# Kernel optimization log

Measured on AMD Instinct MI355X. Metric: run time of the kernel, lower is better.

The kernel has to match this reference:

```python
"""Hybrid streaming encoder trunk, one inference step for two request groups sharing weights.

Each of DEPTH post-norm (DeepNorm) layers: x <- LN(alpha*x + Mix(x)); x <- LN(alpha*x + MLP(x)).
Mix = parallel head groups reading the same input through ONE combined input projection whose columns
are partitioned among: multi-head latent attention (6 heads, chunk-causal), an S5 complex-diagonal SSM
(16 channel groups x 16 channels, 64-dim state each) and RWKV-7 time mixing (6 heads x 64); the three
group outputs (384 | 256 | 384 = D_MIX) are concatenated into ONE output projection.
MLP = squared-ReLU, hidden 4*D_MODEL.

Inputs:
  x_prompt        (BATCH, SEQ, D_MODEL)          first SEQ frames of new streams, positions 0..SEQ-1
  x_sample        (DEC_BATCH, DEC_SEQ, D_MODEL)  next frames of running streams, positions PAST_LEN..
  cache_mla_ckv   (DEPTH, DEC_BATCH, PAST_LEN, KV_RANK)   RMS-normalised compressed KV latent
  cache_mla_krope (DEPTH, DEC_BATCH, PAST_LEN, ROPE_DIM)  rotated decoupled rotary key (shared by heads)
  state_s5        (DEPTH, DEC_BATCH, S5_GROUPS, S5_STATE, 2)   complex SSM state as (re, im)
  state_rwkv      (DEPTH, DEC_BATCH, RWKV_HEADS, RWKV_HEAD, RWKV_HEAD)  wkv matrix state [value, key]
  state_rwkv_shift(DEPTH, DEC_BATCH, 1, RWKV_PROJ)  last projected RWKV row (token shift buffer)
  weights: leading DEPTH axis.
Output tuple:
  y_prompt (BATCH, SEQ, D_MODEL), y_sample (DEC_BATCH, DEC_SEQ, D_MODEL),
  new_ckv_p (DEPTH, BATCH, SEQ, KV_RANK), new_krope_p (DEPTH, BATCH, SEQ, ROPE_DIM),
  new_s5_p (DEPTH, BATCH, S5_GROUPS, S5_STATE, 2), new_rwkv_p (DEPTH, BATCH, RWKV_HEADS, RWKV_HEAD, RWKV_HEAD),
  new_shift_p (DEPTH, BATCH, 1, RWKV_PROJ),
  new_ckv_s (DEPTH, DEC_BATCH, DEC_SEQ, KV_RANK), new_krope_s (DEPTH, DEC_BATCH, DEC_SEQ, ROPE_DIM),
  new_s5_s (DEPTH, DEC_BATCH, S5_GROUPS, S5_STATE, 2), new_rwkv_s (DEPTH, DEC_BATCH, RWKV_HEADS, RWKV_HEAD, RWKV_HEAD),
  new_shift_s (DEPTH, DEC_BATCH, 1, RWKV_PROJ)
"""
import math
import jax, jax.numpy as jnp
from jax import lax

D_MODEL = 1024
BATCH = 8
SEQ = 8192
DEPTH = 2
DEC_BATCH = 16
DEC_SEQ = 32
PAST_LEN = 4096

F32 = jnp.float32
CHUNK = 64
Q_BLOCK = 128
D_MIX = D_MODEL
MLA_HEADS = 6
NOPE_DIM = 64
ROPE_DIM = 32
V_DIM = 64
Q_RANK = 256
KV_RANK = 128
ROPE_BASE = 10000.0
MLA_W = MLA_HEADS * V_DIM
MLA_SCALE = (NOPE_DIM + ROPE_DIM) ** -0.5
MLA_PROJ = Q_RANK + KV_RANK + ROPE_DIM
S5_GROUP_CH = 16
S5_W = 256
S5_GROUPS = S5_W // S5_GROUP_CH
S5_STATE = 64
RWKV_HEADS = 6
RWKV_HEAD = 64
RWKV_W = RWKV_HEADS * RWKV_HEAD
DECAY_LORA = 32
AAA_LORA = 32
GATE_LORA = 64
RWKV_PROJ = 3 * RWKV_W + DECAY_LORA + AAA_LORA + GATE_LORA
RWKV_SPLITS = (RWKV_W, 2 * RWKV_W, 3 * RWKV_W, 3 * RWKV_W + DECAY_LORA, 3 * RWKV_W + DECAY_LORA + AAA_LORA)
N_IN = MLA_PROJ + S5_W + RWKV_PROJ
IN_SPLITS = (Q_RANK, Q_RANK + KV_RANK, MLA_PROJ, MLA_PROJ + S5_W)
D_FF = 4 * D_MODEL
ALPHA = (2 * DEPTH) ** 0.25
BETA = (8 * DEPTH) ** -0.25
LN_EPS = 1e-5
RMS_EPS = 1e-6
GN_EPS = 64e-5
NEG_INF = -1e30


def layer_norm(x, g, b):
    xf = x.astype(F32)
    mu = jnp.mean(xf, -1, keepdims=True)
    var = jnp.mean(jnp.square(xf - mu), -1, keepdims=True)
    return ((xf - mu) * lax.rsqrt(var + LN_EPS) * g.astype(F32) + b.astype(F32)).astype(x.dtype)


def rms_norm(x, g):
    xf = x.astype(F32)
    inv = lax.rsqrt(jnp.mean(jnp.square(xf), -1, keepdims=True) + RMS_EPS)
    return (xf * inv * g.astype(F32)).astype(x.dtype)


def rope_tables(pos):
    inv_freq = ROPE_BASE ** (-jnp.arange(0, ROPE_DIM, 2, dtype=F32) / ROPE_DIM)
    ang = pos.astype(F32)[:, None] * inv_freq[None, :]
    ang = jnp.concatenate([ang, ang], -1)
    return jnp.cos(ang), jnp.sin(ang)


def apply_rope(x, cos, sin):
    shape = (1, cos.shape[0]) + (1,) * (x.ndim - 3) + (ROPE_DIM,)
    c, s = cos.reshape(shape), sin.reshape(shape)
    xf = x.astype(F32)
    x1, x2 = jnp.split(xf, 2, axis=-1)
    return (xf * c + jnp.concatenate([-x2, x1], -1) * s).astype(x.dtype)


def mla_scores(q_nope, q_rope, k_nope, k_rope):
    s = jnp.einsum('bqhd,bkhd->bhqk', q_nope, k_nope) + jnp.einsum('bqhr,bkr->bhqk', q_rope, k_rope)
    return s.astype(F32) * MLA_SCALE


def attend(s, v, mask=None):
    if mask is not None:
        s = jnp.where(mask, s, NEG_INF)
    p = jax.nn.softmax(s, axis=-1).astype(v.dtype)
    return jnp.einsum('bhqk,bkhd->bqhd', p, v)


def mla_prompt_attention(q_nope, q_rope, k_nope, k_rope, v):
    b, s = q_nope.shape[:2]
    key_chunk = jnp.arange(s) // CHUNK

    def query_block(i):
        start = i * Q_BLOCK
        qn = lax.dynamic_slice_in_dim(q_nope, start, Q_BLOCK, axis=1)
        qr = lax.dynamic_slice_in_dim(q_rope, start, Q_BLOCK, axis=1)
        q_chunk = (start + jnp.arange(Q_BLOCK)) // CHUNK
        mask = key_chunk[None, :] <= q_chunk[:, None]
        return attend(mla_scores(qn, qr, k_nope, k_rope), v, mask)

    out = lax.map(query_block, jnp.arange(s // Q_BLOCK))
    return jnp.swapaxes(out, 0, 1).reshape(b, s, MLA_W)


def mla_mixer(q_lat, kv_lat, k_rope_raw, pos, ckv_past, krope_past, prm):
    b, t = q_lat.shape[:2]
    cos, sin = rope_tables(pos)
    q = (rms_norm(q_lat, prm['q_norm_g']) @ prm['w_qb']).reshape(b, t, MLA_HEADS, NOPE_DIM + ROPE_DIM)
    q_nope = q[..., :NOPE_DIM]
    q_rope = apply_rope(q[..., NOPE_DIM:], cos, sin)
    ckv = rms_norm(kv_lat, prm['kv_norm_g'])
    krope = apply_rope(k_rope_raw, cos, sin)
    if ckv_past is None:
        ckv_all, krope_all = ckv, krope
    else:
        ckv_all = jnp.concatenate([ckv_past.astype(ckv.dtype), ckv], 1)
        krope_all = jnp.concatenate([krope_past.astype(krope.dtype), krope], 1)
    kv = (ckv_all @ prm['w_kvb']).reshape(b, ckv_all.shape[1], MLA_HEADS, NOPE_DIM + V_DIM)
    k_nope, v = kv[..., :NOPE_DIM], kv[..., NOPE_DIM:]
    if ckv_past is None:
        out = mla_prompt_attention(q_nope, q_rope, k_nope, krope_all, v)
    else:
        out = attend(mla_scores(q_nope, q_rope, k_nope, krope_all), v).reshape(b, t, MLA_W)
    return out, ckv, krope


def s5_discretize(prm):
    lam = lax.complex(prm['lam_re'].astype(F32), prm['lam_im'].astype(F32))
    dt = jnp.exp(prm['log_dt'].astype(F32))[:, None]
    lam_bar = jnp.exp(lam * dt)
    b = lax.complex(prm['b_re'].astype(F32), prm['b_im'].astype(F32))
    b_bar = ((lam_bar - 1.0) / lam)[..., None] * b
    c = lax.complex(prm['c_re'].astype(F32), prm['c_im'].astype(F32))
    return lam_bar, b_bar, c


def _linear_recurrence_combine(e1, e2):
    a1, b1 = e1
    a2, b2 = e2
    return a1 * a2, a2 * b1 + b2


def s5_block(u_blk, x0, lam_bar, b_bar, c):
    bu = jnp.einsum('gpc,btgc->btgp', b_bar, u_blk.astype(jnp.complex64))
    a = jnp.broadcast_to(lam_bar, bu.shape)
    a_cum, xs = lax.associative_scan(_linear_recurrence_combine, (a, bu), axis=1)
    xs = xs + a_cum * x0[:, None]
    y = jnp.einsum('gcp,btgp->btgc', c, xs).real
    return y, xs[:, -1]


def s5_mixer(u, x0, block_len, prm):
    b, t = u.shape[:2]
    lam_bar, b_bar, c = s5_discretize(prm)
    uf = u.astype(F32)
    ub = jnp.swapaxes(uf.reshape(b, t // block_len, block_len, S5_GROUPS, S5_GROUP_CH), 0, 1)

    def step(state, u_blk):
        y, state = s5_block(u_blk, state, lam_bar, b_bar, c)
        return state, y

    x_last, ys = lax.scan(step, x0, ub)
    y = jnp.swapaxes(ys, 0, 1).reshape(b, t, S5_W) + prm['s5_d'].astype(F32) * uf
    z = jax.nn.gelu(y)
    out = z * jax.nn.sigmoid(z @ prm['w_glu'].astype(F32) + prm['b_glu'].astype(F32))
    return out.astype(u.dtype), jnp.stack([x_last.real, x_last.imag], -1)


def rwkv_scan(r, w, k, v, kk, a, s0):
    xs = tuple(jnp.moveaxis(z.astype(F32), 1, 0) for z in (r, w, k, v, kk, a))

    def step(S, inp):
        r_t, w_t, k_t, v_t, kk_t, a_t = inp
        sa = jnp.einsum('bhij,bhj->bhi', S, -kk_t)
        S = (S * w_t[:, :, None, :] + sa[..., None] * (kk_t * a_t)[:, :, None, :]
             + v_t[..., None] * k_t[:, :, None, :])
        return S, jnp.einsum('bhij,bhj->bhi', S, r_t)

    s_last, ys = lax.scan(step, s0.astype(F32), xs)
    return jnp.moveaxis(ys, 0, 1), s_last


def rwkv_mixer(p, shift0, s0, prm):
    b, t = p.shape[:2]
    heads = (RWKV_HEADS, RWKV_HEAD)
    prev = jnp.concatenate([shift0.astype(p.dtype), p[:, :-1]], 1)
    ps = (p + (prev - p) * prm['mu_shift']).astype(F32)
    r, k, v, wd, ad, gd = jnp.split(ps, RWKV_SPLITS, axis=-1)
    w_log = -jax.nn.softplus(-(prm['w0'] + jnp.tanh(wd) @ prm['w_w2'])) - 0.5
    decay = jnp.exp(-jnp.exp(w_log))
    a = jax.nn.sigmoid(prm['a0'] + ad @ prm['w_a2'])
    g = jax.nn.sigmoid(gd) @ prm['w_g2']
    hs = lambda z: z.reshape(b, t, RWKV_HEADS, RWKV_HEAD)
    r, k, v, decay, a = hs(r), hs(k), hs(v), hs(decay), hs(a)
    kk = k * prm['k_k'].reshape(heads)
    kk = kk / jnp.maximum(jnp.linalg.norm(kk, axis=-1, keepdims=True), 1e-12)
    k = k * (1.0 + (a - 1.0) * prm['k_a'].reshape(heads))
    y, s_last = rwkv_scan(r, decay, k, v, kk, a, s0)
    mu = jnp.mean(y, -1, keepdims=True)
    var = jnp.mean(jnp.square(y - mu), -1, keepdims=True)
    y = ((y - mu) * lax.rsqrt(var + GN_EPS)).reshape(b, t, RWKV_W) * prm['gn_g'] + prm['gn_b']
    bonus = jnp.sum(r * k * prm['r_k'], -1, keepdims=True) * v
    y = (y + bonus.reshape(b, t, RWKV_W)) * g
    return y.astype(p.dtype), s_last, p[:, -1:]


def trunk_layer(x, pos, ckv_past, krope_past, s5_x0, rwkv_s0, shift0, s5_block_len, prm):
    proj = x @ prm['w_in']
    q_lat, kv_lat, k_rope_raw, u, p_rwkv = jnp.split(proj, IN_SPLITS, axis=-1)
    mla_out, ckv, krope = mla_mixer(q_lat, kv_lat, k_rope_raw, pos, ckv_past, krope_past, prm)
    s5_out, s5_state = s5_mixer(u, s5_x0, s5_block_len, prm)
    rwkv_out, rwkv_state, shift = rwkv_mixer(p_rwkv, shift0, rwkv_s0, prm)
    merged = jnp.concatenate([mla_out.astype(x.dtype), s5_out.astype(x.dtype), rwkv_out.astype(x.dtype)], -1)
    x = layer_norm(ALPHA * x + merged @ prm['w_out'], prm['ln1_g'], prm['ln1_b'])
    hidden = jnp.square(jax.nn.relu(x @ prm['w_up']))
    x = layer_norm(ALPHA * x + hidden @ prm['w_down'], prm['ln2_g'], prm['ln2_b'])
    return x, ckv, krope, s5_state, rwkv_state, shift


def setup_inputs(seed: int = 0) -> dict:
    key = jax.random.key(seed)
    ks = iter(jax.random.split(key, 64))

    def nrm(shape, scale):
        return scale * jax.random.normal(next(ks), shape, F32)

    def unif(shape, lo, hi):
        return jax.random.uniform(next(ks), shape, F32, lo, hi)

    L = DEPTH
    G, P, GC = S5_GROUPS, S5_STATE, S5_GROUP_CH
    H, N = RWKV_HEADS, RWKV_HEAD
    return {
        'x_prompt': nrm((BATCH, SEQ, D_MODEL), 1.0),
        'x_sample': nrm((DEC_BATCH, DEC_SEQ, D_MODEL), 1.0),
        'cache_mla_ckv': nrm((L, DEC_BATCH, PAST_LEN, KV_RANK), 1.0),
        'cache_mla_krope': nrm((L, DEC_BATCH, PAST_LEN, ROPE_DIM), 1.0),
        'state_s5': nrm((L, DEC_BATCH, G, P, 2), 0.1),
        'state_rwkv': nrm((L, DEC_BATCH, H, N, N), 0.3),
        'state_rwkv_shift': nrm((L, DEC_BATCH, 1, RWKV_PROJ), 1.0),
        'w_in': nrm((L, D_MODEL, N_IN), D_MODEL ** -0.5),
        'q_norm_g': 1.0 + nrm((L, Q_RANK), 0.02),
        'w_qb': nrm((L, Q_RANK, MLA_HEADS * (NOPE_DIM + ROPE_DIM)), Q_RANK ** -0.5),
        'kv_norm_g': 1.0 + nrm((L, KV_RANK), 0.02),
        'w_kvb': nrm((L, KV_RANK, MLA_HEADS * (NOPE_DIM + V_DIM)), KV_RANK ** -0.5),
        'lam_re': -0.5 + nrm((L, G, P), 0.01),
        'lam_im': math.pi * jnp.arange(P, dtype=F32) + nrm((L, G, P), 0.01),
        'log_dt': unif((L, G), math.log(1e-3), math.log(1e-1)),
        'b_re': nrm((L, G, P, GC), (0.5 / GC) ** 0.5),
        'b_im': nrm((L, G, P, GC), (0.5 / GC) ** 0.5),
        'c_re': nrm((L, G, GC, P), P ** -0.5),
        'c_im': nrm((L, G, GC, P), P ** -0.5),
        's5_d': nrm((L, S5_W), 1.0),
        'w_glu': nrm((L, S5_W, S5_W), S5_W ** -0.5),
        'b_glu': nrm((L, S5_W), 0.02),
        'mu_shift': unif((L, RWKV_PROJ), 0.0, 1.0),
        'w0': unif((L, RWKV_W), -6.0, 1.0),
        'w_w2': nrm((L, DECAY_LORA, RWKV_W), 0.1 * DECAY_LORA ** -0.5),
        'a0': nrm((L, RWKV_W), 0.5),
        'w_a2': nrm((L, AAA_LORA, RWKV_W), 0.1 * AAA_LORA ** -0.5),
        'w_g2': nrm((L, GATE_LORA, RWKV_W), GATE_LORA ** -0.5),
        'k_k': 0.85 + nrm((L, RWKV_W), 0.05),
        'k_a': 1.0 + nrm((L, RWKV_W), 0.05),
        'r_k': nrm((L, H, N), 0.1),
        'gn_g': 1.0 + nrm((L, RWKV_W), 0.02),
        'gn_b': nrm((L, RWKV_W), 0.02),
        'w_out': nrm((L, D_MIX, D_MODEL), BETA * D_MIX ** -0.5),
        'ln1_g': 1.0 + nrm((L, D_MODEL), 0.02),
        'ln1_b': nrm((L, D_MODEL), 0.02),
        'w_up': nrm((L, D_MODEL, D_FF), D_MODEL ** -0.5),
        'w_down': nrm((L, D_FF, D_MODEL), BETA * D_FF ** -0.5),
        'ln2_g': 1.0 + nrm((L, D_MODEL), 0.02),
        'ln2_b': nrm((L, D_MODEL), 0.02),
    }


def reference(x_prompt, x_sample, cache_mla_ckv, cache_mla_krope, state_s5, state_rwkv, state_rwkv_shift,
              w_in, q_norm_g, w_qb, kv_norm_g, w_kvb, lam_re, lam_im, log_dt, b_re, b_im, c_re, c_im,
              s5_d, w_glu, b_glu, mu_shift, w0, w_w2, a0, w_a2, w_g2, k_k, k_a, r_k, gn_g, gn_b,
              w_out, ln1_g, ln1_b, w_up, w_down, ln2_g, ln2_b):
    bp, sp = x_prompt.shape[:2]
    ts = x_sample.shape[1]
    past = cache_mla_ckv.shape[2]
    pos_p = jnp.arange(sp)
    pos_s = past + jnp.arange(ts)
    s5_zero = jnp.zeros((bp, S5_GROUPS, S5_STATE), jnp.complex64)
    rwkv_zero = jnp.zeros((bp, RWKV_HEADS, RWKV_HEAD, RWKV_HEAD), F32)
    shift_zero = jnp.zeros((bp, 1, RWKV_PROJ), x_prompt.dtype)

    xp, xs = x_prompt, x_sample
    ckv_p, krope_p, s5_p, rwkv_p, shift_p = [], [], [], [], []
    ckv_s, krope_s, s5_s, rwkv_s, shift_s = [], [], [], [], []
    for l in range(DEPTH):
        prm = dict(w_in=w_in[l], q_norm_g=q_norm_g[l], w_qb=w_qb[l], kv_norm_g=kv_norm_g[l], w_kvb=w_kvb[l],
                   lam_re=lam_re[l], lam_im=lam_im[l], log_dt=log_dt[l], b_re=b_re[l], b_im=b_im[l],
                   c_re=c_re[l], c_im=c_im[l], s5_d=s5_d[l], w_glu=w_glu[l], b_glu=b_glu[l],
                   mu_shift=mu_shift[l], w0=w0[l], w_w2=w_w2[l], a0=a0[l], w_a2=w_a2[l], w_g2=w_g2[l],
                   k_k=k_k[l], k_a=k_a[l], r_k=r_k[l], gn_g=gn_g[l], gn_b=gn_b[l], w_out=w_out[l],
                   ln1_g=ln1_g[l], ln1_b=ln1_b[l], w_up=w_up[l], w_down=w_down[l], ln2_g=ln2_g[l], ln2_b=ln2_b[l])
        xp, c1, k1, s1, r1, h1 = trunk_layer(xp, pos_p, None, None, s5_zero, rwkv_zero, shift_zero, CHUNK, prm)
        ckv_p.append(c1); krope_p.append(k1); s5_p.append(s1); rwkv_p.append(r1); shift_p.append(h1)
        s5_x0 = lax.complex(state_s5[l, ..., 0].astype(F32), state_s5[l, ..., 1].astype(F32))
        xs, c2, k2, s2, r2, h2 = trunk_layer(xs, pos_s, cache_mla_ckv[l], cache_mla_krope[l], s5_x0,
                                             state_rwkv[l], state_rwkv_shift[l], ts, prm)
        ckv_s.append(c2); krope_s.append(k2); s5_s.append(s2); rwkv_s.append(r2); shift_s.append(h2)

    return (xp, xs,
            jnp.stack(ckv_p), jnp.stack(krope_p), jnp.stack(s5_p), jnp.stack(rwkv_p), jnp.stack(shift_p),
            jnp.stack(ckv_s), jnp.stack(krope_s), jnp.stack(s5_s), jnp.stack(rwkv_s), jnp.stack(shift_s))
```

## Files before the change

kernel.hip:

```cpp
#include <hip/hip_runtime.h>
#include <hip/hip_cooperative_groups.h>
#include <stdint.h>
#include <cstdio>
namespace cg = cooperative_groups;

#ifndef MULTI
#define MULTI 0
#endif

#ifdef NO_SCAN
#define U_SCAN(x) do{}while(0)
#else
#define U_SCAN(x) x
#endif
#ifdef NO_S5
#define U_S5(x) do{}while(0)
#else
#define U_S5(x) x
#endif
#ifdef NO_AS
#define U_AS(x) do{}while(0)
#else
#define U_AS(x) x
#endif
#ifdef NO_AP
#define U_AP(x) do{}while(0)
#else
#define U_AP(x) x
#endif
#ifdef NO_RP
#define U_RP(x) do{}while(0)
#else
#define U_RP(x) x
#endif
#ifdef NO_GEMM
#define U_GEMM(x) do{}while(0)
#else
#define U_GEMM(x) x
#endif
#ifdef NO_INIT
#define U_INIT(x) do{}while(0)
#else
#define U_INIT(x) x
#endif
#ifdef NO_CC
#define U_CC(x) do{}while(0)
#else
#define U_CC(x) x
#endif
#define DI __device__ __forceinline__
typedef unsigned short bfu;
using bf16x8 = __attribute__((ext_vector_type(8))) short;
using s16x4  = __attribute__((ext_vector_type(4))) short;
using f32x4  = __attribute__((ext_vector_type(4))) float;
using f32x16 = __attribute__((ext_vector_type(16))) float;

constexpr int NT = 512;
constexpr int MP = 65536, MS = 512, SP = 8192, TS = 32, SKP = 4160, SKS = 4128;
constexpr float ALPHA = 1.4142135623730951f;
constexpr float QSCALE = 0.10206207261596575f * 1.4426950408889634f;
constexpr size_t MiB = 1048576;

constexpr size_t LW_WIN = 0;
constexpr size_t LW_WQB = LW_WIN + (size_t)2048 * 1024 * 2;
constexpr size_t LW_WKV = LW_WQB + 768 * 256 * 2;
constexpr size_t LW_WGLU = LW_WKV + 768 * 128 * 2;
constexpr size_t LW_WOUT = LW_WGLU + 256 * 256 * 2;
constexpr size_t LW_WUP = LW_WOUT + 1024 * 1024 * 2;
constexpr size_t LW_WDN = LW_WUP + (size_t)4096 * 1024 * 2;
constexpr size_t LW_STRIDE = 23 * MiB;
constexpr size_t OFF_X = 46 * MiB;
constexpr size_t OFF_XS = 174 * MiB;
constexpr size_t OFF_TAB = 175 * MiB;
constexpr size_t OFF_CTL = 176 * MiB;
constexpr size_t OFF_SS = 177 * MiB;
constexpr size_t OFF_P = 233 * MiB;
constexpr size_t S_QL = OFF_SS;
constexpr size_t S_KVL = S_QL + 512 * 256 * 2;
constexpr size_t S_U = S_KVL + 512 * 160 * 2;
constexpr size_t S_PR = S_U + 512 * 256 * 2;
constexpr size_t S_Q = S_PR + 512 * 1280 * 2;
constexpr size_t S_QABS = S_Q + 512 * 576 * 2;
constexpr size_t S_RW = S_QABS + 16 * 6 * 32 * 160 * 2;
constexpr size_t S_G = S_RW + 16 * 6 * 32 * 384 * 2;
constexpr size_t S_BON = S_G + 512 * 384 * 2;
constexpr size_t S_Y = S_BON + 512 * 6 * 4;
constexpr size_t S_MERGED = S_Y + 512 * 384 * 2;
constexpr size_t S_Z = S_MERGED + 512 * 1024 * 2;
constexpr size_t S_HID = S_Z + 512 * 1024 * 4;
constexpr size_t S_KCAT = S_HID + 512 * 4096 * 2;
constexpr size_t S_VT = S_KCAT + (size_t)16 * SKP * 160 * 2;
constexpr size_t S_END = S_VT + (size_t)16 * 128 * SKP * 2;
static_assert(S_END <= OFF_P, "sample scratch overflow");
constexpr size_t P_QL = OFF_P;
constexpr size_t P_KVL = OFF_P + 32 * MiB;
constexpr size_t P_PR = OFF_P + 52 * MiB;
constexpr size_t P_U = OFF_P + 212 * MiB;
constexpr size_t P_Q = OFF_P + 244 * MiB;
constexpr size_t P_KB = OFF_P + 316 * MiB;
constexpr size_t P_VT = OFF_P + 388 * MiB;
constexpr size_t P_RW = OFF_P + 436 * MiB;
constexpr size_t P_G = OFF_P + 724 * MiB;
constexpr size_t P_BON = OFF_P + 772 * MiB;
constexpr size_t P_MERGED = OFF_P;
constexpr size_t P_Y = OFF_P + 128 * MiB;
constexpr size_t P_Z1 = OFF_P + 212 * MiB;
constexpr size_t P_HID = OFF_P;
constexpr size_t P_Z2 = OFF_P + 512 * MiB;
constexpr size_t WS_NEED = OFF_P + 774 * MiB;

constexpr size_t O_YP = 0;
constexpr size_t O_YS = 67108864;
constexpr size_t O_CKVP = O_YS + 524288;
constexpr size_t O_KRP = O_CKVP + 16777216;
constexpr size_t O_S5P = O_KRP + 4194304;
constexpr size_t O_RWP = O_S5P + 32768;
constexpr size_t O_SHP = O_RWP + 393216;
constexpr size_t O_CKVS = O_SHP + 20480;
constexpr size_t O_KRS = O_CKVS + 131072;
constexpr size_t O_S5S = O_KRS + 32768;
constexpr size_t O_RWS = O_S5S + 65536;
constexpr size_t O_SHS = O_RWS + 786432;

enum { I_XP = 0, I_XS, I_CCKV, I_CKR, I_SS5, I_SRW, I_SSH, I_WIN, I_QG, I_WQB, I_KVG, I_WKVB, I_LRE, I_LIM, I_LDT, I_BRE, I_BIM,
       I_CRE, I_CIM, I_S5D, I_WGLU, I_BGLU, I_MU, I_W0, I_WW2, I_A0, I_WA2, I_WG2, I_KK, I_KA, I_RK, I_GNG, I_GNB, I_WOUT,
       I_LN1G, I_LN1B, I_WUP, I_WDN, I_LN2G, I_LN2B };

struct Params { const float* in[40]; float* out; char* ws; int wave; int pad_; };
DI int opaque0() { int z; asm volatile("s_mov_b32 %0, 0" : "=s"(z)); return z; }
DI int lane_id() { return (int)__builtin_amdgcn_mbcnt_hi(~0u, __builtin_amdgcn_mbcnt_lo(~0u, 0u)); }
DI int ltid(const Params& p) { return p.wave * 64 + lane_id(); }
DI Params relaunder(const Params& p) {
  Params q; const int z = opaque0();
  _Pragma("unroll") for (int i = 0; i < 40; ++i) q.in[i] = p.in[i] + z;
  q.out = p.out + z; q.ws = p.ws + z; q.wave = p.wave + z; q.pad_ = 0; return q;
}


constexpr int SHM_MAIN = 131072;
constexpr int SHM_BYTES = SHM_MAIN + 2048;

DI float bf2f(bfu x) { return __uint_as_float(((unsigned)x) << 16); }
DI bfu f2bf(float f) { __bf16 b = (__bf16)f; return __builtin_bit_cast(unsigned short, b); }
DI unsigned pack2(float a, float b) { return (unsigned)f2bf(a) | ((unsigned)f2bf(b) << 16); }
DI float wave_sum(float v) { for (int o = 32; o > 0; o >>= 1) v += __shfl_xor(v, o); return v; }
template <int CTRL> DI float dppf(float x) { return __int_as_float(__builtin_amdgcn_update_dpp(0, __float_as_int(x), CTRL, 0xF, 0xF, false)); }
DI float allred16(float x) { x += dppf<0x128>(x); x += dppf<0x124>(x); x += dppf<0x122>(x); x += dppf<0x121>(x); return x; }
DI float sigmoidf_(float x) { return 1.f / (1.f + __expf(-x)); }
DI float tanhf_(float x) { return 1.f - 2.f / (__expf(2.f * x) + 1.f); }
DI int crow(int reg, int h) { return (reg & 3) + 8 * (reg >> 2) + 4 * h; }

DI void tr_weight(const float* src, int K, int N, int Np, const float* scale, bfu* dst, char* shm, const int tid) {
  float* tile = (float*)shm;
  const int ntk = K / 64, ntn = Np / 64;
  for (int t = blockIdx.x; t < ntk * ntn; t += gridDim.x) {
    const int k0 = (t % ntk) * 64, n0 = (t / ntk) * 64;
    for (int e = tid; e < 4096; e += NT) {
      int r = e >> 6, c = e & 63;
      float v = 0.f;
      if (n0 + c < N) { v = src[(long)(k0 + r) * N + n0 + c]; if (scale) v *= scale[k0 + r]; }
      tile[r * 65 + c] = v;
    }
    __syncthreads();
    for (int e = tid; e < 4096; e += NT) {
      int rn = e >> 6, ck = e & 63;
      dst[(long)(n0 + rn) * K + k0 + ck] = f2bf(tile[ck * 65 + rn]);
    }
    __syncthreads();
  }
}

DI void phase_init(const Params& pin, char* shm) {
  const Params p = relaunder(pin);
  const int tid = ltid(p);
  const long gtid = (long)blockIdx.x * NT + tid, gsz = (long)gridDim.x * NT;
  if (blockIdx.x == 0) for (int i = tid; i < 1024; i += NT) ((unsigned*)(p.ws + OFF_CTL))[i] = 0u;
  float2* tab = (float2*)(p.ws + OFF_TAB);
  for (long i = gtid; i < 8192 * 16; i += gsz) {
    int pos = (int)(i >> 4), k = (int)(i & 15);
    const float inv = exp2f(-(float)k * 0.8304820237218406f);
    const float ang = (float)pos * inv;
    const float s = sinf(ang), c = cosf(ang);
    tab[i] = make_float2(c, s);
  }
  for (int l = 0; l < 2; ++l) {
    char* wb = p.ws + l * LW_STRIDE;
    tr_weight(p.in[I_WIN] + (size_t)l * 1024 * 1952, 1024, 1952, 2048, nullptr, (bfu*)(wb + LW_WIN), shm, tid);
    tr_weight(p.in[I_WQB] + (size_t)l * 256 * 576, 256, 576, 768, p.in[I_QG] + l * 256, (bfu*)(wb + LW_WQB), shm, tid);
    tr_weight(p.in[I_WKVB] + (size_t)l * 128 * 768, 128, 768, 768, p.in[I_KVG] + l * 128, (bfu*)(wb + LW_WKV), shm, tid);
    tr_weight(p.in[I_WGLU] + (size_t)l * 256 * 256, 256, 256, 256, nullptr, (bfu*)(wb + LW_WGLU), shm, tid);
    tr_weight(p.in[I_WOUT] + (size_t)l * 1024 * 1024, 1024, 1024, 1024, nullptr, (bfu*)(wb + LW_WOUT), shm, tid);
    tr_weight(p.in[I_WUP] + (size_t)l * 1024 * 4096, 1024, 4096, 4096, nullptr, (bfu*)(wb + LW_WUP), shm, tid);
    tr_weight(p.in[I_WDN] + (size_t)l * 4096 * 1024, 4096, 1024, 1024, nullptr, (bfu*)(wb + LW_WDN), shm, tid);
  }
  {
    const float4* xp = (const float4*)p.in[I_XP]; uint2* X = (uint2*)(p.ws + OFF_X);
    for (long i = gtid; i < (long)MP * 256; i += gsz) { float4 v = xp[i]; X[i] = make_uint2(pack2(v.x, v.y), pack2(v.z, v.w)); }
    const float4* xs = (const float4*)p.in[I_XS]; uint2* XS = (uint2*)(p.ws + OFF_XS);
    for (long i = gtid; i < (long)MS * 256; i += gsz) { float4 v = xs[i]; XS[i] = make_uint2(pack2(v.x, v.y), pack2(v.z, v.w)); }
  }
}

constexpr int BM = 256, BK = 64, HALF = 128, NXCD = 8, WGM = 8, HT = HALF * BK;
DI int lds_byte(int r, int c) {
  int st = (r >> 4) * 2 + (c >> 5), rr = r & 15, cc = c & 31, ob = rr * 64 + cc * 2;
  return st * 1024 + (ob ^ (((ob >> 9) & 1) << 5));
}
DI void stage_rc(int b, int& R, int& C) {
  int st = b / 1024, sb = b % 1024, swz = sb ^ (((sb >> 9) & 1) << 5);
  R = (st >> 1) * 16 + swz / 64; C = (st & 1) * 32 + (swz % 64) / 2;
}
enum { K_PROJ = 0, K_Q, K_KV, K_GLU, K_RES1, K_UP, K_RES2 };
struct Job { const bfu* A; const bfu* Bt; int lda, ldb, M, N, K, kind, samp; };

DI void gemm_tile(const bfu* A, const bfu* Bt, const int lda, const int ldb, const int K, const int brow, const int bcol,
                  bfu* shm, f32x4 (&acc)[2][2][4][2], const int tidg) {
#define SA(b, h) (shm + ((b) * 2 + (h)) * HT)
#define SB(b, h) (shm + (4 + (b) * 2 + (h)) * HT)
#define STAGE(P, BASE, LD, OFF, br, kt) do { const char* _gb = (const char*)((BASE) + ((long)(br) * (LD) + (long)(kt) * BK)); \
    asm volatile("" : "+s"(_gb)); \
    _Pragma("unroll") for (int _i = 0; _i < 2; ++_i) { \
      __builtin_amdgcn_global_load_lds((const unsigned*)(_gb + (long)_i * 128 * (LD) + OFF), \
        (__attribute__((address_space(3))) unsigned*)((char*)(P) + wv1024 + _i * 8192), 16, 0, 0); } } while (0)
#define LDA(dst, b, h) _Pragma("unroll") for (int m = 0; m < 4; ++m) _Pragma("unroll") for (int k = 0; k < 2; ++k) \
    dst[m][k] = *reinterpret_cast<const bf16x8*>((const char*)SA(b, h) + la + (m * 2048 + k * 1024))
#define LDB(dst, b, h) _Pragma("unroll") for (int n = 0; n < 2; ++n) _Pragma("unroll") for (int k = 0; k < 2; ++k) \
    dst[n][k] = *reinterpret_cast<const bf16x8*>((const char*)SB(b, h) + lb + (n * 2048 + k * 1024))
#define MMA(ai, bj, At, Bx) do { __builtin_amdgcn_s_setprio(1); \
    _Pragma("unroll") for (int m = 0; m < 4; ++m) _Pragma("unroll") for (int n = 0; n < 2; ++n) _Pragma("unroll") for (int k = 0; k < 2; ++k) \
      acc[ai][bj][m][n] = __builtin_amdgcn_mfma_f32_16x16x32_bf16(At[m][k], Bx[n][k], acc[ai][bj][m][n], 0, 0, 0); \
    __builtin_amdgcn_s_setprio(0); } while (0)
#define WAIT_V(n) asm volatile("s_waitcnt vmcnt(" #n ")" ::: "memory")
#define WAIT_L(n) asm volatile("s_waitcnt lgkmcnt(" #n ")" ::: "memory")
#define BAR __builtin_amdgcn_s_barrier()
#define SCHED __builtin_amdgcn_sched_barrier(0)
  const int tb16 = tidg * 16;
  const int wv1024 = __builtin_amdgcn_readfirstlane(tidg >> 6) * 1024;
  const int wid = tidg >> 6, lane = tidg & 63, wr = wid >> 2, wc = wid & 3, fr = lane & 15, fq = lane >> 4;
  _Pragma("unroll") for (int a = 0; a < 2; ++a) _Pragma("unroll") for (int b = 0; b < 2; ++b) _Pragma("unroll") for (int m = 0; m < 4; ++m) _Pragma("unroll") for (int n = 0; n < 2; ++n) acc[a][b][m][n] = f32x4{0.f, 0.f, 0.f, 0.f};
  bf16x8 At[4][2], B0[2][2], B1[2][2];
  const int nt = K / BK;
  unsigned aoff, boff;
  { int _r, _c; stage_rc(tb16, _r, _c); aoff = (unsigned)(_r * lda + _c) * 2u; boff = (unsigned)(_r * ldb + _c) * 2u; }
  const int sw_ = (fr * 64 + fq * 16) ^ ((((fr * 64 + fq * 16) >> 9) & 1) << 5);
  const int la = wr * 8192 + sw_, lb = wc * 4096 + sw_;
  STAGE(SB(0, 0), Bt, ldb, boff, bcol, 0); STAGE(SA(0, 0), A, lda, aoff, brow, 0);
  STAGE(SB(0, 1), Bt, ldb, boff, bcol + HALF, 0); STAGE(SA(0, 1), A, lda, aoff, brow + HALF, 0);
  if (wr == 1) BAR;
  WAIT_V(4); BAR;
  STAGE(SB(1, 0), Bt, ldb, boff, bcol, 1); STAGE(SA(1, 0), A, lda, aoff, brow, 1); STAGE(SB(1, 1), Bt, ldb, boff, bcol + HALF, 1);
  WAIT_V(6); BAR;
  for (int t = 0; t < nt - 2; t += 2) {
    LDB(B0, 0, 0); SCHED; LDA(At, 0, 0); STAGE(SA(1, 1), A, lda, aoff, brow + HALF, t + 1);
    WAIT_L(8); BAR; WAIT_L(0); MMA(0, 0, At, B0); BAR; SCHED;
    LDB(B1, 0, 1); STAGE(SB(0, 0), Bt, ldb, boff, bcol, t + 2);
    BAR; WAIT_L(0); MMA(0, 1, At, B1); BAR;
    LDA(At, 0, 1); STAGE(SA(0, 0), A, lda, aoff, brow, t + 2);
    BAR; WAIT_L(0); MMA(1, 0, At, B0); BAR; SCHED;
    STAGE(SB(0, 1), Bt, ldb, boff, bcol + HALF, t + 2);
    WAIT_V(6); BAR; MMA(1, 1, At, B1); BAR;
    LDB(B0, 1, 0); SCHED; LDA(At, 1, 0); STAGE(SA(0, 1), A, lda, aoff, brow + HALF, t + 2);
    WAIT_L(8); BAR; WAIT_L(0); MMA(0, 0, At, B0); BAR; SCHED;
    LDB(B1, 1, 1); STAGE(SB(1, 0), Bt, ldb, boff, bcol, t + 3);
    BAR; WAIT_L(0); MMA(0, 1, At, B1); BAR;
    LDA(At, 1, 1); STAGE(SA(1, 0), A, lda, aoff, brow, t + 3);
    BAR; WAIT_L(0); MMA(1, 0, At, B0); BAR; SCHED;
    STAGE(SB(1, 1), Bt, ldb, boff, bcol + HALF, t + 3);
    WAIT_V(6); BAR; MMA(1, 1, At, B1); BAR;
  }
  { LDB(B0, 0, 0); LDA(At, 0, 0); STAGE(SA(1, 1), A, lda, aoff, brow + HALF, nt - 1);
    BAR; WAIT_L(0); MMA(0, 0, At, B0); BAR;
    LDB(B1, 0, 1); BAR; WAIT_L(0); MMA(0, 1, At, B1); BAR;
    LDA(At, 0, 1); WAIT_V(4); BAR; WAIT_L(0); MMA(1, 0, At, B0); MMA(1, 1, At, B1); BAR; }
  { LDB(B0, 1, 0); LDA(At, 1, 0); WAIT_V(2); BAR; WAIT_L(0); MMA(0, 0, At, B0); BAR;
    LDB(B1, 1, 1); WAIT_V(0); BAR; WAIT_L(0); MMA(0, 1, At, B1); BAR;
    LDA(At, 1, 1); BAR; WAIT_L(0); MMA(1, 0, At, B0); MMA(1, 1, At, B1); BAR; }
  if (wr == 0) BAR;
}

template <class F>
DI void epi_loop(f32x4 (&acc)[2][2][4][2], int wr, int wc, int fq, F f) {
  _Pragma("unroll") for (int ai = 0; ai < 2; ++ai) _Pragma("unroll") for (int bj = 0; bj < 2; ++bj) _Pragma("unroll") for (int m = 0; m < 4; ++m)
    f(ai * 128 + wr * 64 + m * 16 + fq * 4, bj * 128 + wc * 32, acc[ai][bj][m][0], acc[ai][bj][m][1]);
}

DI void gemm_epilogue(const Params& pin, const Job& jb, int layer, int brow, int bcol, f32x4 (&acc)[2][2][4][2], const float* rs) {
  const Params p = relaunder(pin);
  const int tide = ltid(p);
  const int wid = tide >> 6, lane = tide & 63, wr = wid >> 2, wc = wid & 3, fr = lane & 15, fq = lane >> 4;
  const int samp = jb.samp, T = samp ? TS : SP, kind = jb.kind;
  char* ws = p.ws;
  if (kind == K_PROJ) {
    bfu* QL = (bfu*)(ws + (samp ? S_QL : P_QL)); bfu* KVL = (bfu*)(ws + (samp ? S_KVL : P_KVL));
    bfu* U = (bfu*)(ws + (samp ? S_U : P_U)); bfu* PR = (bfu*)(ws + (samp ? S_PR : P_PR));
    float* osh = p.out + (samp ? O_SHS : O_SHP) + (size_t)layer * (samp ? 16 : 8) * 1280;
    epi_loop(acc, wr, wc, fq, [&](int rl, int cbl, const f32x4& v0, const f32x4& v1) {
      const int r0 = brow + rl;
      _Pragma("unroll") for (int n = 0; n < 2; ++n) {
        const f32x4 v = n ? v1 : v0;
        const int c = bcol + cbl + n * 16 + fr;
        bfu* dst; int ld, cc;
        if (c < 256) { dst = QL; ld = 256; cc = c; }
        else if (c < 416) { dst = KVL; ld = 160; cc = c - 256; }
        else if (c < 672) { dst = U; ld = 256; cc = c - 416; }
        else { dst = PR; ld = 1280; cc = c - 672; }
        if (c < 1952) {
          _Pragma("unroll") for (int j = 0; j < 4; ++j) dst[(long)(r0 + j) * ld + cc] = f2bf(v[j]);
          if (c >= 672) {
            _Pragma("unroll") for (int j = 0; j < 4; ++j) { const int r = r0 + j; if ((r % T) == T - 1) osh[(size_t)(r / T) * 1280 + (c - 672)] = v[j]; }
          }
        }
      }
    });
  } else if (kind == K_KV) {
    bfu* KB = (bfu*)(ws + P_KB); bfu* VT = (bfu*)(ws + P_VT);
    epi_loop(acc, wr, wc, fq, [&](int rl, int cbl, const f32x4& v0, const f32x4& v1) {
      const int r0 = brow + rl; const int b = r0 / SP, t0 = r0 % SP;
      const float s0 = rs[rl], s1 = rs[rl + 1], s2 = rs[rl + 2], s3 = rs[rl + 3];
      _Pragma("unroll") for (int n = 0; n < 2; ++n) {
        const f32x4 v = n ? v1 : v0;
        const int c = bcol + cbl + n * 16 + fr; const int h = c >> 7, w = c & 127;
        if (w < 64) {
          bfu* kp = KB + ((long)(b * 6 + h) * SP + t0) * 96 + w;
          kp[0] = f2bf(v[0] * s0); kp[96] = f2bf(v[1] * s1); kp[192] = f2bf(v[2] * s2); kp[288] = f2bf(v[3] * s3);
        } else {
          *(uint2*)(VT + ((long)(b * 6 + h) * 64 + (w - 64)) * SP + t0) = make_uint2(pack2(v[0] * s0, v[1] * s1), pack2(v[2] * s2, v[3] * s3));
        }
      }
    });
  } else if (kind == K_GLU) {
    const bfu* U = (const bfu*)(ws + (samp ? S_U : P_U)); bfu* MG = (bfu*)(ws + (samp ? S_MERGED : P_MERGED));
    const float* bgl = p.in[I_BGLU] + layer * 256;
    epi_loop(acc, wr, wc, fq, [&](int rl, int cbl, const f32x4& v0, const f32x4& v1) {
      const int r0 = brow + rl;
      _Pragma("unroll") for (int n = 0; n < 2; ++n) {
        const f32x4 v = n ? v1 : v0;
        const int c = bcol + cbl + n * 16 + fr; const float bg = bgl[c];
        _Pragma("unroll") for (int j = 0; j < 4; ++j) { const long r = r0 + j; const float z = bf2f(U[r * 256 + c]);
          MG[r * 1024 + 384 + c] = f2bf(z * sigmoidf_(v[j] + bg)); }
      }
    });
  } else if (kind == K_RES1 || kind == K_RES2) {
    float* Z = (float*)(ws + (samp ? S_Z : (kind == K_RES1 ? P_Z1 : P_Z2)));
    const bfu* X = (const bfu*)(ws + (samp ? OFF_XS : OFF_X));
    epi_loop(acc, wr, wc, fq, [&](int rl, int cbl, const f32x4& v0, const f32x4& v1) {
      const int r0 = brow + rl;
      _Pragma("unroll") for (int n = 0; n < 2; ++n) {
        const f32x4 v = n ? v1 : v0;
        const int c = bcol + cbl + n * 16 + fr;
        _Pragma("unroll") for (int j = 0; j < 4; ++j) { const long r = r0 + j; Z[r * 1024 + c] = ALPHA * bf2f(X[r * 1024 + c]) + v[j]; }
      }
    });
  } else if (kind == K_UP) {
    bfu* H = (bfu*)(ws + (samp ? S_HID : P_HID));
    epi_loop(acc, wr, wc, fq, [&](int rl, int cbl, const f32x4& v0, const f32x4& v1) {
      const int r0 = brow + rl;
      _Pragma("unroll") for (int n = 0; n < 2; ++n) {
        const f32x4 v = n ? v1 : v0;
        const int c = bcol + cbl + n * 16 + fr;
        _Pragma("unroll") for (int j = 0; j < 4; ++j) { const long r = r0 + j; const float x = fmaxf(v[j], 0.f); H[r * 4096 + c] = f2bf(x * x); }
      }
    });
  } else {
    bfu* Q = (bfu*)(ws + (samp ? S_Q : P_Q));
    const float2* tab = (const float2*)(ws + OFF_TAB);
    epi_loop(acc, wr, wc, fq, [&](int rl, int cbl, const f32x4& v0, const f32x4& v1) {
      const int r0 = brow + rl; const int cb = bcol + cbl;
      if (cb < 576) {
        const bool rope = (cb % 96) == 64;
        _Pragma("unroll") for (int j = 0; j < 4; ++j) {
          const int r = r0 + j; const float s = rs[rl + j];
          float a = v0[j] * s, b = v1[j] * s;
          if (rope) { const int pos = (r % T) + (samp ? 4096 : 0); const float2 cs = tab[pos * 16 + fr];
            const float a2 = a * cs.x - b * cs.y, b2 = b * cs.x + a * cs.y; a = a2; b = b2; }
          Q[(long)r * 576 + cb + fr] = f2bf(a); Q[(long)r * 576 + cb + 16 + fr] = f2bf(b);
        }
      }
    });
  }
}

DI Job get_job(const Params& pin, int kind, int layer, int samp) {
  const Params p = relaunder(pin);
  char* ws = p.ws; char* wb = ws + layer * LW_STRIDE;
  Job j; j.kind = kind; j.samp = samp; j.M = samp ? MS : MP;
  switch (kind) {
    case K_PROJ: j.A = (const bfu*)(ws + (samp ? OFF_XS : OFF_X)); j.lda = 1024; j.Bt = (const bfu*)(wb + LW_WIN); j.ldb = 1024; j.N = 2048; j.K = 1024; break;
    case K_Q: j.A = (const bfu*)(ws + (samp ? S_QL : P_QL)); j.lda = 256; j.Bt = (const bfu*)(wb + LW_WQB); j.ldb = 256; j.N = 768; j.K = 256; break;
    case K_KV: j.A = (const bfu*)(ws + P_KVL); j.lda = 160; j.Bt = (const bfu*)(wb + LW_WKV); j.ldb = 128; j.N = 768; j.K = 128; break;
    case K_GLU: j.A = (const bfu*)(ws + (samp ? S_U : P_U)); j.lda = 256; j.Bt = (const bfu*)(wb + LW_WGLU); j.ldb = 256; j.N = 256; j.K = 256; break;
    case K_RES1: j.A = (const bfu*)(ws + (samp ? S_MERGED : P_MERGED)); j.lda = 1024; j.Bt = (const bfu*)(wb + LW_WOUT); j.ldb = 1024; j.N = 1024; j.K = 1024; break;
    case K_UP: j.A = (const bfu*)(ws + (samp ? OFF_XS : OFF_X)); j.lda = 1024; j.Bt = (const bfu*)(wb + LW_WUP); j.ldb = 1024; j.N = 4096; j.K = 1024; break;
    default: j.A = (const bfu*)(ws + (samp ? S_HID : P_HID)); j.lda = 4096; j.Bt = (const bfu*)(wb + LW_WDN); j.ldb = 4096; j.N = 1024; j.K = 4096; break;
  }
  return j;
}

DI void gemm_do_tile(const Params& pin, const Job& jb, int layer, int wgid, char* shm) {
  const Params p = relaunder(pin);
  const int nM = jb.M / BM, nN = jb.N / BM, nwg = nM * nN;
  { int q = nwg / NXCD, r = nwg % NXCD, xcd = wgid % NXCD, off = wgid / NXCD;
    wgid = (xcd < r ? xcd * (q + 1) : r * (q + 1) + (xcd - r) * q) + off; }
  const int nig = WGM * nN, gid = wgid / nig, fm = gid * WGM, gsz = min(nM - fm, WGM);
  const int pm = fm + ((wgid % nig) % gsz), pn = (wgid % nig) / gsz, brow = pm * BM, bcol = pn * BM;
  f32x4 acc[2][2][4][2];
  gemm_tile(jb.A, jb.Bt, jb.lda, jb.ldb, jb.K, brow, bcol, (bfu*)shm, acc, ltid(p));
  float* rs = (float*)(shm + SHM_MAIN);
  if (jb.kind == K_Q || jb.kind == K_KV) {
    const int tid = ltid(p), row = tid >> 1, half = tid & 1, kh = jb.K / 2;
    const bfu* ap = jb.A + (long)(brow + row) * jb.lda + half * kh;
    float ss = 0.f;
    for (int i = 0; i < kh; i += 8) { uint4 u = *(const uint4*)(ap + i);
      unsigned w[4] = {u.x, u.y, u.z, u.w};
      _Pragma("unroll") for (int k = 0; k < 4; ++k) { float a = bf2f(w[k] & 0xffff), b = bf2f(w[k] >> 16); ss += a * a + b * b; } }
    ss += __shfl_xor(ss, 1);
    float inv = rsqrtf(ss / (float)jb.K + 1e-6f);
    if (jb.kind == K_Q) inv *= QSCALE;
    if (half == 0) rs[row] = inv;
  }
  __syncthreads();
  gemm_epilogue(p, jb, layer, brow, bcol, acc, rs);
  __syncthreads();
}

DI void ln_rows(const Params& pin, int layer, int which  , int final_) {
  const Params p = relaunder(pin);
  const int tidw = ltid(p); const int wave = tidw >> 6, lane = tidw & 63;
  const float* g = p.in[which ? I_LN2G : I_LN1G] + layer * 1024;
  const float* bta = p.in[which ? I_LN2B : I_LN1B] + layer * 1024;
  for (int row = blockIdx.x * 8 + wave; row < MP + MS; row += gridDim.x * 8) {
    const int samp = row >= MP; const long r = samp ? row - MP : row;
    const float* Z = (const float*)(p.ws + (samp ? S_Z : (which ? P_Z2 : P_Z1))) + r * 1024;
    float4 v[4]; float s = 0.f;
    _Pragma("unroll") for (int k = 0; k < 4; ++k) { v[k] = *(const float4*)(Z + k * 256 + lane * 4); s += v[k].x + v[k].y + v[k].z + v[k].w; }
    const float mu = wave_sum(s) * (1.f / 1024);
    float q = 0.f;
    _Pragma("unroll") for (int k = 0; k < 4; ++k) { float a = v[k].x - mu, b = v[k].y - mu, c = v[k].z - mu, d = v[k].w - mu; q += a * a + b * b + c * c + d * d; }
    const float rstd = rsqrtf(wave_sum(q) * (1.f / 1024) + 1e-5f);
    bfu* X = (bfu*)(p.ws + (samp ? OFF_XS : OFF_X)) + r * 1024;
    float* O = p.out + (samp ? O_YS : O_YP) + r * 1024;
    _Pragma("unroll") for (int k = 0; k < 4; ++k) {
      const int c = k * 256 + lane * 4;
      float4 gg = *(const float4*)(g + c), bb = *(const float4*)(bta + c);
      float o0 = (v[k].x - mu) * rstd * gg.x + bb.x, o1 = (v[k].y - mu) * rstd * gg.y + bb.y;
      float o2 = (v[k].z - mu) * rstd * gg.z + bb.z, o3 = (v[k].w - mu) * rstd * gg.w + bb.w;
      if (final_) *(float4*)(O + c) = make_float4(o0, o1, o2, o3);
      else *(uint2*)(X + c) = make_uint2(pack2(o0, o1), pack2(o2, o3));
    }
  }
}

DI void mla_prep_unit(const Params& pin, int layer, int samp, int unit) {
  const Params p = relaunder(pin);
  const int tidw = ltid(p); const int wave = tidw >> 6, lane = tidw & 63;
  const int T = samp ? TS : SP;
  const bfu* KVL = (const bfu*)(p.ws + (samp ? S_KVL : P_KVL));
  const float2* tab = (const float2*)(p.ws + OFF_TAB);
  const float g0 = p.in[I_KVG][layer * 128 + 2 * lane], g1 = p.in[I_KVG][layer * 128 + 2 * lane + 1];
  for (int i = 0; i < 8; ++i) {
    const int r = unit * 64 + i * 8 + wave; const int b = r / T, t = r % T;
    unsigned pr = *(const unsigned*)(KVL + (long)r * 160 + lane * 2);
    float x0 = bf2f(pr & 0xffff), x1 = bf2f(pr >> 16);
    float ss = wave_sum(x0 * x0 + x1 * x1);
    float inv = rsqrtf(ss * (1.f / 128) + 1e-6f);
    float c0 = x0 * inv * g0, c1 = x1 * inv * g1;
    if (!samp) {
      *(float2*)(p.out + O_CKVP + ((size_t)(layer * 8 + b) * SP + t) * 128 + 2 * lane) = make_float2(c0, c1);
    } else {
      *(float2*)(p.out + O_CKVS + ((size_t)(layer * 16 + b) * TS + t) * 128 + 2 * lane) = make_float2(c0, c1);
      bfu* KC = (bfu*)(p.ws + S_KCAT); bfu* VT = (bfu*)(p.ws + S_VT);
      *(unsigned*)(KC + ((long)b * SKP + 4096 + t) * 160 + 2 * lane) = pack2(c0, c1);
      VT[((long)b * 128 + 2 * lane) * SKP + 4096 + t] = f2bf(c0);
      VT[((long)b * 128 + 2 * lane + 1) * SKP + 4096 + t] = f2bf(c1);
    }
    if (lane < 16) {
      float xa = bf2f(KVL[(long)r * 160 + 128 + lane]), xb = bf2f(KVL[(long)r * 160 + 144 + lane]);
      const int pos = t + (samp ? 4096 : 0);
      float2 cs = tab[pos * 16 + lane];
      float o1 = xa * cs.x - xb * cs.y, o2 = xb * cs.x + xa * cs.y;
      if (!samp) {
        float* o = p.out + O_KRP + ((size_t)(layer * 8 + b) * SP + t) * 32; o[lane] = o1; o[lane + 16] = o2;
        bfu* KB = (bfu*)(p.ws + P_KB);
        for (int h = 0; h < 6; ++h) { bfu* kr = KB + ((long)(b * 6 + h) * SP + t) * 96 + 64; kr[lane] = f2bf(o1); kr[lane + 16] = f2bf(o2); }
      } else {
        float* o = p.out + O_KRS + ((size_t)(layer * 16 + b) * TS + t) * 32; o[lane] = o1; o[lane + 16] = o2;
        bfu* kr = (bfu*)(p.ws + S_KCAT) + ((long)b * SKP + 4096 + t) * 160 + 128; kr[lane] = f2bf(o1); kr[lane + 16] = f2bf(o2);
      }
    }
  }
}

DI void cache_conv_unit(const Params& pin, int layer, int unit, char* shm) {
  const Params p = relaunder(pin);
  const int tid = ltid(p), b = unit >> 6, t0 = (unit & 63) * 64;
  const float* ck = p.in[I_CCKV] + ((size_t)(layer * 16 + b) * 4096 + t0) * 128;
  const float* kr = p.in[I_CKR] + ((size_t)(layer * 16 + b) * 4096 + t0) * 32;
  bfu* KC = (bfu*)(p.ws + S_KCAT) + ((long)b * SKP + t0) * 160; bfu* VT = (bfu*)(p.ws + S_VT) + (long)b * 128 * SKP + t0;
  bfu* tl = (bfu*)shm;
  _Pragma("unroll") for (int i = 0; i < 4; ++i) { int e = tid + i * NT, tok = e >> 5, c4 = (e & 31) * 4;
    float4 v = *(const float4*)(ck + tok * 128 + c4);
    *(uint2*)(KC + (long)tok * 160 + c4) = make_uint2(pack2(v.x, v.y), pack2(v.z, v.w));
    tl[(c4 + 0) * 72 + tok] = f2bf(v.x); tl[(c4 + 1) * 72 + tok] = f2bf(v.y); tl[(c4 + 2) * 72 + tok] = f2bf(v.z); tl[(c4 + 3) * 72 + tok] = f2bf(v.w); }
  _Pragma("unroll") for (int i = 0; i < 4; ++i) { int e = tid + i * NT, tok = e >> 5, c = e & 31; KC[(long)tok * 160 + 128 + c] = f2bf(kr[tok * 32 + c]); }
  __syncthreads();
  _Pragma("unroll") for (int i = 0; i < 2; ++i) { int e = tid + i * NT, c = e >> 3, part = e & 7;
    *(uint4*)(VT + (long)c * SKP + part * 8) = *(const uint4*)(tl + c * 72 + part * 8); }
  __syncthreads();
}

DI void rwkv_prep_unit(const Params& pin, int layer, int samp, int unit, char* shm) {
  const Params p = relaunder(pin);
  const int tid = ltid(p), wave = tid >> 6, lane = tid & 63;
  const int T = samp ? TS : SP; const int r0 = unit * 32, b = r0 / T, t0 = r0 % T;
  const bfu* PR = (const bfu*)(p.ws + (samp ? S_PR : P_PR));
  const float* mu = p.in[I_MU] + layer * 1280;
  const float* sh0 = samp ? p.in[I_SSH] + (size_t)(layer * 16 + b) * 1280 : nullptr;
  float* lor = (float*)shm;
  for (int e = tid; e < 4096; e += NT) {
    const int tk = e >> 7, c = e & 127, col = 1152 + c;
    float cur = bf2f(PR[(long)(r0 + tk) * 1280 + col]);
    float prev = (t0 + tk == 0) ? (sh0 ? sh0[col] : 0.f) : bf2f(PR[(long)(r0 + tk - 1) * 1280 + col]);
    float ps = cur + (prev - cur) * mu[col];
    lor[e] = (c < 32) ? tanhf_(ps) : (c < 64 ? ps : sigmoidf_(ps));
  }
  __syncthreads();
  if (wave < 6) {
    const int h = wave, c = h * 64 + lane;
    bfu* RW = (bfu*)(p.ws + (samp ? S_RW : P_RW)); bfu* G = (bfu*)(p.ws + (samp ? S_G : P_G)); float* BON = (float*)(p.ws + (samp ? S_BON : P_BON));
    {
      float ww[32], wa[32];
      const float* W2 = p.in[I_WW2] + (size_t)layer * 32 * 384, *A2 = p.in[I_WA2] + (size_t)layer * 32 * 384;
      _Pragma("unroll") for (int k = 0; k < 32; ++k) { ww[k] = W2[k * 384 + c]; wa[k] = A2[k * 384 + c]; }
      const float w0 = p.in[I_W0][layer * 384 + c], a0 = p.in[I_A0][layer * 384 + c], kkc = p.in[I_KK][layer * 384 + c],
                  kac = p.in[I_KA][layer * 384 + c], rkc = p.in[I_RK][layer * 384 + c];
      const float mur = mu[c], muk = mu[384 + c], muv = mu[768 + c];
      float pr_, pk_, pv_;
      if (t0 == 0) { pr_ = sh0 ? sh0[c] : 0.f; pk_ = sh0 ? sh0[384 + c] : 0.f; pv_ = sh0 ? sh0[768 + c] : 0.f; }
      else { const bfu* q = PR + (long)(r0 - 1) * 1280; pr_ = bf2f(q[c]); pk_ = bf2f(q[384 + c]); pv_ = bf2f(q[768 + c]); }
      for (int tk = 0; tk < 32; ++tk) {
        const float* lr = lor + tk * 128;
        float accw = w0, acca = a0;
        _Pragma("unroll") for (int k = 0; k < 32; k += 4) { float4 x = *(const float4*)(lr + k);
          accw += x.x * ww[k] + x.y * ww[k + 1] + x.z * ww[k + 2] + x.w * ww[k + 3]; }
        _Pragma("unroll") for (int k = 0; k < 32; k += 4) { float4 x = *(const float4*)(lr + 32 + k);
          acca += x.x * wa[k] + x.y * wa[k + 1] + x.z * wa[k + 2] + x.w * wa[k + 3]; }
        const bfu* q = PR + (long)(r0 + tk) * 1280;
        const float cr = bf2f(q[c]), ck = bf2f(q[384 + c]), cv = bf2f(q[768 + c]);
        const float r = cr + (pr_ - cr) * mur, k = ck + (pk_ - ck) * muk, v = cv + (pv_ - cv) * muv;
        pr_ = cr; pk_ = ck; pv_ = cv;
        const float z = -accw;
        const float sp = fmaxf(z, 0.f) + __logf(1.f + __expf(-fabsf(z)));
        const float wlog = -sp - 0.5f;
        const float e = __expf(wlog);
        const float d = 1.f - __expf(-e);
        const float a = sigmoidf_(acca);
        const float kkr = k * kkc;
        const float n2 = wave_sum(kkr * kkr);
        const float kk = kkr / fmaxf(sqrtf(n2), 1e-12f);
        const float k2 = k * (1.f + (a - 1.f) * kac);
        const float bon = wave_sum(r * k2 * rkc);
        const long tok = (long)(b * 6 + h) * T + t0 + tk;
        bfu* o = RW + tok * 384;
        o[lane] = f2bf(d); o[64 + lane] = f2bf(k2); o[128 + lane] = f2bf(kk); o[192 + lane] = f2bf(-kk * a); o[256 + lane] = f2bf(r); o[320 + lane] = f2bf(v);
        if (lane == 0) BON[(long)(r0 + tk) * 6 + h] = bon;
      }
    }
    {
      float wg[64];
      const float* G2 = p.in[I_WG2] + (size_t)layer * 64 * 384;
      _Pragma("unroll") for (int k = 0; k < 64; ++k) wg[k] = G2[k * 384 + c];
      for (int tk = 0; tk < 32; ++tk) {
        const float* lr = lor + tk * 128;
        float accg = 0.f;
        _Pragma("unroll") for (int k = 0; k < 64; k += 4) { float4 x = *(const float4*)(lr + 64 + k);
          accg += x.x * wg[k] + x.y * wg[k + 1] + x.z * wg[k + 2] + x.w * wg[k + 3]; }
        G[(long)(r0 + tk) * 384 + c] = f2bf(accg);
      }
    }
  }
  __syncthreads();
}

DI void rwkv_scan_unit(const Params& pin, int layer, int samp, int unit, char* shm) {
  const Params p = relaunder(pin);
  const int tid = ltid(p), wave = tid >> 6, lane = tid & 63, rg = lane >> 4, cgi = lane & 15;
  const int T = samp ? TS : SP; const int b = unit / 6, h = unit % 6;
  const int row0 = wave * 8 + rg * 2, col0 = cgi * 4;
  const bfu* RW = (const bfu*)(p.ws + (samp ? S_RW : P_RW)) + (long)unit * T * 384;
  bfu* Y = (bfu*)(p.ws + (samp ? S_Y : P_Y)) + (long)b * T * 384 + h * 64;
  float S[2][4];
  if (samp) { const float* s0 = p.in[I_SRW] + ((size_t)(layer * 16 + b) * 6 + h) * 4096;
    _Pragma("unroll") for (int rr = 0; rr < 2; ++rr) { float4 v = *(const float4*)(s0 + (row0 + rr) * 64 + col0); S[rr][0] = v.x; S[rr][1] = v.y; S[rr][2] = v.z; S[rr][3] = v.w; } }
  else { _Pragma("unroll") for (int rr = 0; rr < 2; ++rr) _Pragma("unroll") for (int c = 0; c < 4; ++c) S[rr][c] = 0.f; }
  const int nch = T / 32;
  uint4 st[3];
  _Pragma("unroll") for (int i = 0; i < 3; ++i) st[i] = *(const uint4*)(RW + (long)(tid + i * NT) * 8);
  for (int ch = 0; ch < nch; ++ch) {
    float* L = (float*)(shm + (ch & 1) * 49152);
    _Pragma("unroll") for (int i = 0; i < 3; ++i) { const unsigned w[4] = {st[i].x, st[i].y, st[i].z, st[i].w}; float* d = L + (tid + i * NT) * 8;
      *(float4*)d = make_float4(bf2f(w[0] & 0xffff), bf2f(w[0] >> 16), bf2f(w[1] & 0xffff), bf2f(w[1] >> 16));
      *(float4*)(d + 4) = make_float4(bf2f(w[2] & 0xffff), bf2f(w[2] >> 16), bf2f(w[3] & 0xffff), bf2f(w[3] >> 16)); }
    __syncthreads();
    if (ch + 1 < nch) _Pragma("unroll") for (int i = 0; i < 3; ++i) st[i] = *(const uint4*)(RW + (long)(ch + 1) * 32 * 384 + (long)(tid + i * NT) * 8);
    for (int s = 0; s < 32; ++s) {
      const float* q = L + s * 384;
      const float4 d4 = *(const float4*)(q + col0), k4 = *(const float4*)(q + 64 + col0), kk4 = *(const float4*)(q + 128 + col0),
                   ka4 = *(const float4*)(q + 192 + col0), r4 = *(const float4*)(q + 256 + col0);
      const float2 v2 = *(const float2*)(q + 320 + row0);
      const float w0 = 1.f - d4.x, w1 = 1.f - d4.y, w2 = 1.f - d4.z, w3 = 1.f - d4.w;
      float yv[2];
      _Pragma("unroll") for (int rr = 0; rr < 2; ++rr) {
        const float vv = rr ? v2.y : v2.x;
        float sa = S[rr][0] * kk4.x + S[rr][1] * kk4.y + S[rr][2] * kk4.z + S[rr][3] * kk4.w;
        const float b0 = S[rr][0] * w0 + vv * k4.x, b1 = S[rr][1] * w1 + vv * k4.y, b2 = S[rr][2] * w2 + vv * k4.z, b3 = S[rr][3] * w3 + vv * k4.w;
        sa = allred16(sa);
        S[rr][0] = b0 + sa * ka4.x; S[rr][1] = b1 + sa * ka4.y; S[rr][2] = b2 + sa * ka4.z; S[rr][3] = b3 + sa * ka4.w;
        float y = S[rr][0] * r4.x + S[rr][1] * r4.y + S[rr][2] * r4.z + S[rr][3] * r4.w;
        yv[rr] = allred16(y);
      }
      if (cgi == 0) *(unsigned*)(Y + (long)(ch * 32 + s) * 384 + row0) = pack2(yv[0], yv[1]);
    }
  }
  float* so = p.out + (samp ? O_RWS : O_RWP) + ((size_t)(layer * (samp ? 16 : 8) + b) * 6 + h) * 4096;
  _Pragma("unroll") for (int rr = 0; rr < 2; ++rr) *(float4*)(so + (row0 + rr) * 64 + col0) = make_float4(S[rr][0], S[rr][1], S[rr][2], S[rr][3]);
  __syncthreads();
}

DI void s5_unit(const Params& pin, int layer, int samp, int unit, char* shm) {
  const Params p = relaunder(pin);
  const int tid = ltid(p), wave = tid >> 6, lane = tid & 63;
  const int T = samp ? TS : SP; const int b = unit >> 1, g = (unit & 1) * 8 + wave;
  const int gp = (layer * 16 + g) * 64 + lane;
  const float lre = p.in[I_LRE][gp], lim = p.in[I_LIM][gp];
  const float dt = expf(p.in[I_LDT][layer * 16 + g]);
  const float ang = lim * dt;
  const float sn = sinf(ang), cs = cosf(ang);
  const float mag = expf(lre * dt);
  const float lr = mag * cs, li = mag * sn;
  const float nr = lr - 1.f, ni = li, den = lre * lre + lim * lim;
  const float cr_ = (nr * lre + ni * lim) / den, ci_ = (ni * lre - nr * lim) / den;
  float Br[16], Bi[16];
  { const float* bre = p.in[I_BRE] + (size_t)gp * 16, *bim = p.in[I_BIM] + (size_t)gp * 16;
    _Pragma("unroll") for (int c = 0; c < 16; ++c) { const float br = bre[c], bi = bim[c]; Br[c] = cr_ * br - ci_ * bi; Bi[c] = cr_ * bi + ci_ * br; } }
  bf16x8 Cf[4];
  { const int n = lane & 15, kg = lane >> 4;
    const float* cre = p.in[I_CRE] + ((size_t)(layer * 16 + g) * 16 + n) * 64, *cim = p.in[I_CIM] + ((size_t)(layer * 16 + g) * 16 + n) * 64;
    _Pragma("unroll") for (int s = 0; s < 4; ++s) _Pragma("unroll") for (int j = 0; j < 8; ++j) { int k = 32 * s + 8 * kg + j;
      float v = (k < 64) ? cre[k] : -cim[k - 64]; Cf[s][j] = (short)f2bf(v); } }
  const float Dd = p.in[I_S5D][layer * 256 + g * 16 + (lane & 15)];
  float xr = 0.f, xi = 0.f;
  if (samp) { const float* s0 = p.in[I_SS5] + ((size_t)(layer * 16 + b) * 16 + g) * 128 + lane * 2; xr = s0[0]; xi = s0[1]; }
  char* wsm = shm + wave * 6144;
  float* ut = (float*)wsm; bfu* xt = (bfu*)(wsm + 1024);
  bfu* U = (bfu*)(p.ws + (samp ? S_U : P_U)) + (long)b * T * 256 + g * 16;
  uint4 un = make_uint4(0, 0, 0, 0);
  if (lane < 32) un = *(const uint4*)(U + (long)(lane >> 1) * 256 + (lane & 1) * 8);
  for (int t0 = 0; t0 < T; t0 += 16) {
    if (lane < 32) { const unsigned w[4] = {un.x, un.y, un.z, un.w}; float* d = ut + (lane >> 1) * 16 + (lane & 1) * 8;
      *(float4*)d = make_float4(bf2f(w[0] & 0xffff), bf2f(w[0] >> 16), bf2f(w[1] & 0xffff), bf2f(w[1] >> 16));
      *(float4*)(d + 4) = make_float4(bf2f(w[2] & 0xffff), bf2f(w[2] >> 16), bf2f(w[3] & 0xffff), bf2f(w[3] >> 16)); }
    if (t0 + 16 < T && lane < 32) un = *(const uint4*)(U + (long)(t0 + 16 + (lane >> 1)) * 256 + (lane & 1) * 8);
    __builtin_amdgcn_fence(__ATOMIC_RELEASE, "wavefront"); __builtin_amdgcn_wave_barrier(); __builtin_amdgcn_fence(__ATOMIC_ACQUIRE, "wavefront");
    for (int tt = 0; tt < 16; ++tt) {
      const float4* up = (const float4*)(ut + tt * 16);
      const float4 u0 = up[0], u1 = up[1], u2 = up[2], u3 = up[3];
      const float u[16] = {u0.x, u0.y, u0.z, u0.w, u1.x, u1.y, u1.z, u1.w, u2.x, u2.y, u2.z, u2.w, u3.x, u3.y, u3.z, u3.w};
      float br = 0.f, bi = 0.f;
      _Pragma("unroll") for (int c = 0; c < 16; ++c) { br += Br[c] * u[c]; bi += Bi[c] * u[c]; }
      const float nxr = lr * xr - li * xi + br, nxi = lr * xi + li * xr + bi;
      xr = nxr; xi = nxi;
      xt[tt * 136 + lane] = f2bf(xr); xt[tt * 136 + 64 + lane] = f2bf(xi);
    }
    __builtin_amdgcn_fence(__ATOMIC_RELEASE, "wavefront"); __builtin_amdgcn_wave_barrier(); __builtin_amdgcn_fence(__ATOMIC_ACQUIRE, "wavefront");
    f32x4 acc = {0.f, 0.f, 0.f, 0.f};
    { const int row = lane & 15, kg = lane >> 4;
      _Pragma("unroll") for (int s = 0; s < 4; ++s) { bf16x8 a = *(const bf16x8*)(xt + row * 136 + 32 * s + 8 * kg);
        acc = __builtin_amdgcn_mfma_f32_16x16x32_bf16(a, Cf[s], acc, 0, 0, 0); } }
    { const int ch = lane & 15, tq = lane >> 4;
      _Pragma("unroll") for (int r = 0; r < 4; ++r) { const int tk = tq * 4 + r;
        float y = acc[r] + Dd * ut[tk * 16 + ch];
        float z = 0.5f * y * (1.f + tanhf_(0.7978845608028654f * (y + 0.044715f * y * y * y)));
        U[(long)(t0 + tk) * 256 + ch] = f2bf(z); } }
    __builtin_amdgcn_fence(__ATOMIC_RELEASE, "wavefront"); __builtin_amdgcn_wave_barrier(); __builtin_amdgcn_fence(__ATOMIC_ACQUIRE, "wavefront");
  }
  float* so = p.out + (samp ? O_S5S : O_S5P) + ((size_t)(layer * (samp ? 16 : 8) + b) * 16 + g) * 128 + lane * 2;
  so[0] = xr; so[1] = xi;
}

template <int DQK, int DV>
struct Attn {
  static constexpr int PK = DQK * 2 + 16, PV = 144;
  static constexpr int KT_BYTES = 64 * PK, VT_BYTES = DV * PV, BUF = KT_BYTES + VT_BYTES;
  static constexpr int NCK = 64 * DQK / 8, NCV = DV * 8, NC = NCK + NCV, NLD = (NC + NT - 1) / NT;
  static_assert(NLD <= 5, "NLD");
  static constexpr int NS = DQK / 16, NMT = DV / 32;
  static_assert(2 * BUF + 49152 <= SHM_MAIN, "attn LDS");


  struct St { uint4 a0, a1, a2, a3, a4; };
  template <int I> static DI void g1(uint4& s, const bfu* Kbase, const bfu* Vtbase, long Tstride, int tile, const int tid) {
    if constexpr (I < NLD) { const int c = tid + I * NT;
      if (c < NCK) s = *(const uint4*)(Kbase + (long)tile * 64 * DQK + (long)c * 8);
      else if (c < NC) { const int cv = c - NCK, d = cv >> 3, part = cv & 7; s = *(const uint4*)(Vtbase + (long)d * Tstride + (long)tile * 64 + part * 8); } }
  }
  template <int I> static DI void s1(const uint4& s, char* base, const int tid) {
    if constexpr (I < NLD) { const int c = tid + I * NT;
      if (c < NCK) { const int row = c / (DQK / 8), col = c % (DQK / 8); *(uint4*)(base + row * PK + col * 16) = s; }
      else if (c < NC) { const int cv = c - NCK, d = cv >> 3, part = cv & 7; *(uint4*)(base + KT_BYTES + d * PV + part * 16) = s; } }
  }
  static DI void gload(St& st, const bfu* Kbase, const bfu* Vtbase, long Tstride, int tile, const int tid) {
    g1<0>(st.a0, Kbase, Vtbase, Tstride, tile, tid); g1<1>(st.a1, Kbase, Vtbase, Tstride, tile, tid); g1<2>(st.a2, Kbase, Vtbase, Tstride, tile, tid);
    g1<3>(st.a3, Kbase, Vtbase, Tstride, tile, tid); g1<4>(st.a4, Kbase, Vtbase, Tstride, tile, tid);
  }
  static DI void lstore(const St& st, char* shm, int buf, const int tid) {
    char* base = shm + buf * BUF;
    s1<0>(st.a0, base, tid); s1<1>(st.a1, base, tid); s1<2>(st.a2, base, tid); s1<3>(st.a3, base, tid); s1<4>(st.a4, base, tid);
  }
  static DI void run(const bfu* Kbase, const bfu* Vtbase, long Tstride, int ntiles_unit, int my_ntiles, int key_limit,
                     const bfu* qptr  , char* shm, f32x16 (&O)[NMT], float& lsum, const int tid) {
    const int lane = tid & 63, ln = lane & 31, hh = lane >> 5;
    bf16x8 qf[NS];
    if (my_ntiles > 0) _Pragma("unroll") for (int s = 0; s < NS; ++s) qf[s] = *(const bf16x8*)(qptr + s * 16 + hh * 8);
    else _Pragma("unroll") for (int s = 0; s < NS; ++s) qf[s] = bf16x8{0, 0, 0, 0, 0, 0, 0, 0};
    _Pragma("unroll") for (int mt = 0; mt < NMT; ++mt) _Pragma("unroll") for (int r = 0; r < 16; ++r) O[mt][r] = 0.f;
    float mrun = -1e30f, l = 0.f;
    St st; st.a0 = st.a1 = st.a2 = st.a3 = st.a4 = make_uint4(0, 0, 0, 0);
    gload(st, Kbase, Vtbase, Tstride, 0, tid); lstore(st, shm, 0, tid); __syncthreads();
    for (int kt = 0; kt < ntiles_unit; ++kt) {
      if (kt + 1 < ntiles_unit) gload(st, Kbase, Vtbase, Tstride, kt + 1, tid);
      if (kt < my_ntiles) {
        const char* kb = shm + (kt & 1) * BUF; const char* vb = kb + KT_BYTES;
        f32x16 s[2];
        _Pragma("unroll") for (int k2 = 0; k2 < 2; ++k2) {
          _Pragma("unroll") for (int r = 0; r < 16; ++r) s[k2][r] = 0.f;
          _Pragma("unroll") for (int si = 0; si < NS; ++si) {
            bf16x8 a = *(const bf16x8*)(kb + (k2 * 32 + ln) * PK + (si * 16 + hh * 8) * 2);
            s[k2] = __builtin_amdgcn_mfma_f32_32x32x16_bf16(a, qf[si], s[k2], 0, 0, 0);
          }
        }
        if ((kt + 1) * 64 > key_limit) {
          _Pragma("unroll") for (int k2 = 0; k2 < 2; ++k2) _Pragma("unroll") for (int r = 0; r < 16; ++r) { int key = kt * 64 + k2 * 32 + crow(r, hh); if (key >= key_limit) s[k2][r] = -1e30f; }
        }
        float mx = -1e30f;
        _Pragma("unroll") for (int k2 = 0; k2 < 2; ++k2) _Pragma("unroll") for (int r = 0; r < 16; ++r) mx = fmaxf(mx, s[k2][r]);
        mx = fmaxf(mx, __shfl_xor(mx, 32));
        const float mnew = fmaxf(mrun, mx);
        const float corr = __builtin_amdgcn_exp2f(mrun - mnew);
        mrun = mnew; l *= corr;
        _Pragma("unroll") for (int mt = 0; mt < NMT; ++mt) _Pragma("unroll") for (int r = 0; r < 16; ++r) O[mt][r] *= corr;
        _Pragma("unroll") for (int k2 = 0; k2 < 2; ++k2) _Pragma("unroll") for (int r = 0; r < 16; ++r) { float pv = __builtin_amdgcn_exp2f(s[k2][r] - mnew); l += pv; s[k2][r] = pv; }
        _Pragma("unroll") for (int k2 = 0; k2 < 2; ++k2) _Pragma("unroll") for (int sp = 0; sp < 2; ++sp) {
          bf16x8 pf;
          _Pragma("unroll") for (int j = 0; j < 8; ++j) pf[j] = (short)f2bf(s[k2][8 * sp + j]);
          _Pragma("unroll") for (int mt = 0; mt < NMT; ++mt) {
            const char* vp = vb + (mt * 32 + ln) * PV + (k2 * 32 + sp * 16 + hh * 4) * 2;
            s16x4 lo = *(const s16x4*)vp, hi = *(const s16x4*)(vp + 16);
            bf16x8 vf = __builtin_shufflevector(lo, hi, 0, 1, 2, 3, 4, 5, 6, 7);
            O[mt] = __builtin_amdgcn_mfma_f32_32x32x16_bf16(vf, pf, O[mt], 0, 0, 0);
          }
        }
      }
      if (kt + 1 < ntiles_unit) lstore(st, shm, (kt + 1) & 1, tid);
      __syncthreads();
    }
    lsum = l + __shfl_xor(l, 32);
  }
};

DI void attn_prompt_unit(const Params& pin, int unit, char* shm) {
  const Params p = relaunder(pin);
  const int qb = 31 - unit / 48, bh = unit % 48, b = bh / 6, h = bh % 6;
  const int tidu = ltid(p);
  const int wave = tidu >> 6, lane = tidu & 63, ln = lane & 31, hh = lane >> 5;
  const int q0 = qb * 256 + wave * 32;
  const bfu* Kb = (const bfu*)(p.ws + P_KB) + (long)bh * SP * 96;
  const bfu* Vt = (const bfu*)(p.ws + P_VT) + (long)bh * 64 * SP;
  const bfu* Q = (const bfu*)(p.ws + P_Q) + ((long)b * SP + q0 + ln) * 576 + h * 96;
  f32x16 O[2]; float lsum;
  Attn<96, 64>::run(Kb, Vt, SP, qb * 4 + 4, q0 / 64 + 1, 1 << 30, Q, shm, O, lsum, tidu);
  const float inv = 1.f / lsum;
  bfu* MG = (bfu*)(p.ws + P_MERGED) + ((long)b * SP + q0 + ln) * 1024 + h * 64;
  _Pragma("unroll") for (int mt = 0; mt < 2; ++mt) _Pragma("unroll") for (int g = 0; g < 4; ++g) {
    const int d0 = mt * 32 + 8 * g + 4 * hh;
    *(uint2*)(MG + d0) = make_uint2(pack2(O[mt][4 * g] * inv, O[mt][4 * g + 1] * inv), pack2(O[mt][4 * g + 2] * inv, O[mt][4 * g + 3] * inv));
  }
}

DI void attn_sample_unit(const Params& pin, int layer, int b, char* shm) {
  const Params p = relaunder(pin);
  const int tid = ltid(p), wave = tid >> 6, lane = tid & 63, ln = lane & 31, hh = lane >> 5;
  const bfu* Qs = (const bfu*)(p.ws + S_Q);
  bfu* QA = (bfu*)(p.ws + S_QABS);
  const float* WK = p.in[I_WKVB] + (size_t)layer * 128 * 768;
  for (int it = tid; it < 768; it += NT) {
    const int h = it >> 7, c = it & 127;
    float wcol[64];
    _Pragma("unroll") for (int d = 0; d < 64; d += 4) { float4 v = *(const float4*)(WK + c * 768 + h * 128 + d); wcol[d] = v.x; wcol[d + 1] = v.y; wcol[d + 2] = v.z; wcol[d + 3] = v.w; }
    for (int row = 0; row < 32; ++row) {
      const bfu* q = Qs + (long)(b * 32 + row) * 576 + h * 96;
      float acc = 0.f;
      _Pragma("unroll") for (int d = 0; d < 64; ++d) acc += bf2f(q[d]) * wcol[d];
      QA[((long)(b * 6 + h) * 32 + row) * 160 + c] = f2bf(acc);
    }
  }
  for (int e = tid; e < 6 * 32 * 32; e += NT) { const int h = e >> 10, row = (e >> 5) & 31, c = e & 31;
    QA[((long)(b * 6 + h) * 32 + row) * 160 + 128 + c] = Qs[(long)(b * 32 + row) * 576 + h * 96 + 64 + c]; }
  __threadfence(); __syncthreads();
  const bfu* Kc = (const bfu*)(p.ws + S_KCAT) + (long)b * SKP * 160;
  const bfu* Vt = (const bfu*)(p.ws + S_VT) + (long)b * 128 * SKP;
  const int hw = wave < 6 ? wave : 0;
  const bfu* Q = QA + ((long)(b * 6 + hw) * 32 + ln) * 160;
  bfu* stash = (bfu*)(shm + 2 * Attn<160, 64>::BUF);
  for (int half = 0; half < 2; ++half) {
    f32x16 O[2]; float lsum;
    Attn<160, 64>::run(Kc, Vt + (long)half * 64 * SKP, SKP, 65, wave < 6 ? 65 : 0, SKS, Q, shm, O, lsum, tid);
    if (wave < 6) { const float inv = 1.f / lsum;
      _Pragma("unroll") for (int mt = 0; mt < 2; ++mt) _Pragma("unroll") for (int r = 0; r < 16; ++r)
        stash[half * 12288 + (wave * 32 + ln) * 64 + mt * 32 + crow(r, hh)] = f2bf(O[mt][r] * inv); }
    __syncthreads();
  }
  if (wave < 6) {
    const int h = wave, c = lane;
    float acc[32];
    _Pragma("unroll") for (int r = 0; r < 32; ++r) acc[r] = 0.f;
    for (int d = 0; d < 128; ++d) { const float w = WK[d * 768 + h * 128 + 64 + c];
      const bfu* o = stash + (d >> 6) * 12288 + h * 32 * 64 + (d & 63);
      _Pragma("unroll") for (int r = 0; r < 32; ++r) acc[r] += bf2f(o[r * 64]) * w; }
    bfu* MG = (bfu*)(p.ws + S_MERGED);
    _Pragma("unroll") for (int r = 0; r < 32; ++r) MG[(long)(b * 32 + r) * 1024 + h * 64 + c] = f2bf(acc[r]);
  }
  __syncthreads();
}

DI void rwkv_post(const Params& pin, int layer) {
  const Params p = relaunder(pin);
  const int tidw = ltid(p); const int wave = tidw >> 6, lane = tidw & 63;
  const long total = (long)(MP + MS) * 6;
  for (long u = (long)blockIdx.x * 8 + wave; u < total; u += (long)gridDim.x * 8) {
    const int samp = u >= (long)MP * 6; const long uu = samp ? u - (long)MP * 6 : u;
    const long r = uu / 6; const int h = (int)(uu % 6); const int T = samp ? TS : SP;
    const long b = r / T, t = r % T; const int c = h * 64 + lane;
    const bfu* Y = (const bfu*)(p.ws + (samp ? S_Y : P_Y)); const bfu* G = (const bfu*)(p.ws + (samp ? S_G : P_G));
    const float* BON = (const float*)(p.ws + (samp ? S_BON : P_BON)); const bfu* RW = (const bfu*)(p.ws + (samp ? S_RW : P_RW));
    const float y = bf2f(Y[r * 384 + c]);
    const float mu = wave_sum(y) * (1.f / 64);
    const float dv = y - mu;
    const float var = wave_sum(dv * dv) * (1.f / 64);
    const float v = bf2f(RW[((b * 6 + h) * T + t) * 384 + 320 + lane]);
    float o = dv * rsqrtf(var + 64e-5f) * p.in[I_GNG][layer * 384 + c] + p.in[I_GNB][layer * 384 + c];
    o = (o + BON[r * 6 + h] * v) * bf2f(G[r * 384 + c]);
    bfu* MG = (bfu*)(p.ws + (samp ? S_MERGED : P_MERGED));
    MG[r * 1024 + 640 + c] = f2bf(o);
  }
}

DI void run_phase(const Params& p, int ph, char* shm) {
  if (ph == 0) { U_INIT(phase_init(p, shm)); return; }
  const int layer = (ph - 1) / 9, sub = (ph - 1) % 9;
  const int bid = blockIdx.x, G = gridDim.x;
  int nj = 0, k0 = 0, k1 = 0, k2 = 0, s0 = 0, s1 = 1, s2 = 0, n0 = 0, n1 = 0, n2 = 0;
  if (sub == 0) { nj = 2; k0 = k1 = K_PROJ; n0 = 2048; n1 = 16; }
  else if (sub == 1) { nj = 3; k0 = k1 = K_Q; k2 = K_KV; n0 = 768; n1 = 6; n2 = 768; }
  else if (sub == 3) { nj = 2; k0 = k1 = K_GLU; n0 = 256; n1 = 2; }
  else if (sub == 4) { nj = 2; k0 = k1 = K_RES1; n0 = 1024; n1 = 8; }
  else if (sub == 6) { nj = 2; k0 = k1 = K_UP; n0 = 4096; n1 = 32; }
  else if (sub == 7) { nj = 2; k0 = k1 = K_RES2; n0 = 1024; n1 = 8; }
  if (nj > 0) {
    const int tot = n0 + n1 + n2;
    for (int t = bid; t < tot; t += G) {
      int kind, samp, lt;
      if (t < n0) { kind = k0; samp = s0; lt = t; } else if (t < n0 + n1) { kind = k1; samp = s1; lt = t - n0; } else { kind = k2; samp = s2; lt = t - n0 - n1; }
      const Job j = get_job(p, kind, layer, samp);
      U_GEMM(gemm_do_tile(p, j, layer, lt, shm));
    }
  }
  if (sub == 1) {
    const int nrp = 2048, nrs = 16, nmp = 1024, nms = 8, ncc = 1024;
    const int e3 = nrp, e4 = e3 + nrs, e5 = e4 + nmp, e6 = e5 + nms, e7 = e6 + ncc;
    for (int t = bid; t < e7; t += G) {
      if (t < e4) U_RP(rwkv_prep_unit(p, layer, t >= e3, t < e3 ? t : t - e3, shm));
      else if (t < e6) mla_prep_unit(p, layer, t >= e5, t < e5 ? t - e4 : t - e5);
      else U_CC(cache_conv_unit(p, layer, t - e6, shm));
    }
  } else if (sub == 2) {
    unsigned* ctr = (unsigned*)(p.ws + OFF_CTL) + layer;
    int* su = (int*)(shm + SHM_MAIN + 1024);
    const int total = 48 + 16 + 16 + 1536 + 96 + 32;
    while (true) {
      if (ltid(p) == 0) *su = (int)atomicAdd(ctr, 1u);
      __syncthreads();
      const int u = *su;
      __syncthreads();
      if (u >= total) break;
      if (u < 48 || (u >= 1616 && u < 1712)) U_SCAN(rwkv_scan_unit(p, layer, u >= 48, u < 48 ? u : u - 1616, shm));
      else if (u < 64 || u >= 1712) U_S5(s5_unit(p, layer, u >= 64, u < 64 ? u - 48 : u - 1712, shm));
      else if (u < 80) U_AS(attn_sample_unit(p, layer, u - 64, shm));
      else U_AP(attn_prompt_unit(p, u - 80, shm));
      __syncthreads();
    }
  } else if (sub == 3) {
    rwkv_post(p, layer);
  } else if (sub == 5) {
    ln_rows(p, layer, 0, 0);
  } else if (sub == 8) {
    ln_rows(p, layer, 1, layer == 1);
  }
}

constexpr int NPHASE = 19;

__global__ void __launch_bounds__(NT) mega(Params p, int ph_lo, int ph_hi) {
  __shared__ __attribute__((aligned(16))) char shm[SHM_BYTES];
  p.wave = __builtin_amdgcn_readfirstlane((int)(threadIdx.x >> 6));
#if MULTI
  for (int ph = ph_lo; ph < ph_hi; ++ph) run_phase(p, ph, shm);
#else
  cg::grid_group grid = cg::this_grid();
  for (int ph = ph_lo; ph < ph_hi; ++ph) { run_phase(p, ph, shm); if (ph + 1 < ph_hi) grid.sync(); }
#endif
}

extern "C" void kernel_launch(void* const* d_in, const int* in_sizes, int n_in, void* d_out, int out_size, void* d_ws, size_t ws_size,
                              hipStream_t stream) {
  Params p{};
  _Pragma("unroll") for (int i = 0; i < 40; ++i) p.in[i] = (const float*)d_in[i];
  p.out = (float*)d_out; p.ws = (char*)d_ws;
  if (ws_size < WS_NEED) { fprintf(stderr, "workspace too small: %zu < %zu\n", ws_size, (size_t)WS_NEED); return; }
#if MULTI
  for (int ph = 0; ph < NPHASE; ++ph) {
    hipLaunchKernelGGL(mega, dim3(256), dim3(NT), 0, stream, p, ph, ph + 1);
  }
#else
  static int grid_blocks = 0;
  if (!grid_blocks) {
    int dev = 0, cus = 0, per_cu = 0;
    hipGetDevice(&dev);
    hipDeviceGetAttribute(&cus, hipDeviceAttributeMultiprocessorCount, dev);
    hipOccupancyMaxActiveBlocksPerMultiprocessor(&per_cu, mega, NT, 0);
    if (per_cu > 1) per_cu = 1;
    grid_blocks = cus * per_cu;
  }
  int lo = 0, hi = NPHASE;
  void* args[] = {&p, &lo, &hi};
  hipError_t e = hipLaunchCooperativeKernel((void*)mega, dim3(grid_blocks), dim3(NT), args, 0, stream);
  if (e != hipSuccess) fprintf(stderr, "cooperative launch failed: %s (grid %d)\n", hipGetErrorString(e), grid_blocks);
#endif
}
```

Before: 12.54 ms.

## Vectorize GEMM epilogue stores, split RWKV scan units, separate S5 output buffer

The GEMM epilogues now do a quad transpose across lanes with DPP so each lane holds four consecutive columns, turning scattered 2-byte stores into packed 8-byte stores and vectorised loads. The RWKV scan is split into two half-row units per head, doubling the parallel units while keeping 4 waves active. The S5 output gets its own buffer instead of overwriting U in place. Other changes: wave_sum uses DPP plus readlane, rwkv_post batches four rows per wave, and phases are driven from a configurable schedule table. The split scan leaves half the waves idle in each unit, and the DPP shuffles add instruction cost.

```diff
diff --git a/kernel.hip b/kernel.hip
--- a/kernel.hip
+++ b/kernel.hip
@@ -90,7 +90,8 @@
 constexpr size_t S_HID = S_Z + 512 * 1024 * 4;
 constexpr size_t S_KCAT = S_HID + 512 * 4096 * 2;
 constexpr size_t S_VT = S_KCAT + (size_t)16 * SKP * 160 * 2;
-constexpr size_t S_END = S_VT + (size_t)16 * 128 * SKP * 2;
+constexpr size_t S_ZS5 = S_VT + (size_t)16 * 128 * SKP * 2;
+constexpr size_t S_END = S_ZS5 + 512 * 256 * 2;
 static_assert(S_END <= OFF_P, "sample scratch overflow");
 constexpr size_t P_QL = OFF_P;
 constexpr size_t P_KVL = OFF_P + 32 * MiB;
@@ -104,6 +105,7 @@
 constexpr size_t P_BON = OFF_P + 772 * MiB;
 constexpr size_t P_MERGED = OFF_P;
 constexpr size_t P_Y = OFF_P + 128 * MiB;
+constexpr size_t P_ZS5 = OFF_P + 176 * MiB;
 constexpr size_t P_Z1 = OFF_P + 212 * MiB;
 constexpr size_t P_HID = OFF_P;
 constexpr size_t P_Z2 = OFF_P + 512 * MiB;
@@ -143,9 +145,15 @@
 DI float bf2f(bfu x) { return __uint_as_float(((unsigned)x) << 16); }
 DI bfu f2bf(float f) { __bf16 b = (__bf16)f; return __builtin_bit_cast(unsigned short, b); }
 DI unsigned pack2(float a, float b) { return (unsigned)f2bf(a) | ((unsigned)f2bf(b) << 16); }
-DI float wave_sum(float v) { for (int o = 32; o > 0; o >>= 1) v += __shfl_xor(v, o); return v; }
+
 template <int CTRL> DI float dppf(float x) { return __int_as_float(__builtin_amdgcn_update_dpp(0, __float_as_int(x), CTRL, 0xF, 0xF, false)); }
 DI float allred16(float x) { x += dppf<0x128>(x); x += dppf<0x124>(x); x += dppf<0x122>(x); x += dppf<0x121>(x); return x; }
+DI float wave_sum(float v) {
+  v = allred16(v);
+  const int iv = __float_as_int(v);
+  return __int_as_float(__builtin_amdgcn_readlane(iv, 0)) + __int_as_float(__builtin_amdgcn_readlane(iv, 16)) +
+         __int_as_float(__builtin_amdgcn_readlane(iv, 32)) + __int_as_float(__builtin_amdgcn_readlane(iv, 48));
+}
 DI float sigmoidf_(float x) { return 1.f / (1.f + __expf(-x)); }
 DI float tanhf_(float x) { return 1.f - 2.f / (__expf(2.f * x) + 1.f); }
 DI int crow(int reg, int h) { return (reg & 3) + 8 * (reg >> 2) + 4 * h; }
@@ -284,97 +292,117 @@
     f(ai * 128 + wr * 64 + m * 16 + fq * 4, bj * 128 + wc * 32, acc[ai][bj][m][0], acc[ai][bj][m][1]);
 }
 
+DI f32x4 quad_tr(f32x4 v, const bool o1, const bool o2) {
+  const float s0 = o1 ? v[0] : v[1], s1 = o1 ? v[2] : v[3];
+  const float r0 = dppf<0xB1>(s0), r1 = dppf<0xB1>(s1);
+  if (o1) { v[0] = r0; v[2] = r1; } else { v[1] = r0; v[3] = r1; }
+  const float t0 = o2 ? v[0] : v[2], t1 = o2 ? v[1] : v[3];
+  const float q0 = dppf<0x4E>(t0), q1 = dppf<0x4E>(t1);
+  if (o2) { v[0] = q0; v[1] = q1; } else { v[2] = q0; v[3] = q1; }
+  return v;
+}
+
 DI void gemm_epilogue(const Params& pin, const Job& jb, int layer, int brow, int bcol, f32x4 (&acc)[2][2][4][2], const float* rs) {
   const Params p = relaunder(pin);
   const int tide = ltid(p);
   const int wid = tide >> 6, lane = tide & 63, wr = wid >> 2, wc = wid & 3, fr = lane & 15, fq = lane >> 4;
-  const int samp = jb.samp, T = samp ? TS : SP, kind = jb.kind;
+  const int samp = jb.samp, T = samp ? TS : SP, LT = samp ? 5 : 13, kind = jb.kind;
+  const bool o1 = lane & 1, o2 = lane & 2; const int fl = fr & 3, fc = fr & 12;
   char* ws = p.ws;
   if (kind == K_PROJ) {
     bfu* QL = (bfu*)(ws + (samp ? S_QL : P_QL)); bfu* KVL = (bfu*)(ws + (samp ? S_KVL : P_KVL));
     bfu* U = (bfu*)(ws + (samp ? S_U : P_U)); bfu* PR = (bfu*)(ws + (samp ? S_PR : P_PR));
     float* osh = p.out + (samp ? O_SHS : O_SHP) + (size_t)layer * (samp ? 16 : 8) * 1280;
     epi_loop(acc, wr, wc, fq, [&](int rl, int cbl, const f32x4& v0, const f32x4& v1) {
-      const int r0 = brow + rl;
+      const int r = brow + rl + fl;
       _Pragma("unroll") for (int n = 0; n < 2; ++n) {
-        const f32x4 v = n ? v1 : v0;
-        const int c = bcol + cbl + n * 16 + fr;
-        bfu* dst; int ld, cc;
-        if (c < 256) { dst = QL; ld = 256; cc = c; }
-        else if (c < 416) { dst = KVL; ld = 160; cc = c - 256; }
-        else if (c < 672) { dst = U; ld = 256; cc = c - 416; }
-        else { dst = PR; ld = 1280; cc = c - 672; }
-        if (c < 1952) {
-          _Pragma("unroll") for (int j = 0; j < 4; ++j) dst[(long)(r0 + j) * ld + cc] = f2bf(v[j]);
-          if (c >= 672) {
-            _Pragma("unroll") for (int j = 0; j < 4; ++j) { const int r = r0 + j; if ((r % T) == T - 1) osh[(size_t)(r / T) * 1280 + (c - 672)] = v[j]; }
-          }
+        const f32x4 v = quad_tr(n ? v1 : v0, o1, o2);
+        const int c = bcol + cbl + n * 16 + fc;
+        const uint2 pk = make_uint2(pack2(v[0], v[1]), pack2(v[2], v[3]));
+        if (c < 256) *(uint2*)(QL + (long)r * 256 + c) = pk;
+        else if (c < 416) *(uint2*)(KVL + (long)r * 160 + (c - 256)) = pk;
+        else if (c < 672) *(uint2*)(U + (long)r * 256 + (c - 416)) = pk;
+        else if (c < 1952) {
+          *(uint2*)(PR + (long)r * 1280 + (c - 672)) = pk;
+          if ((r & (T - 1)) == T - 1) *(float4*)(osh + (size_t)(r >> LT) * 1280 + (c - 672)) = make_float4(v[0], v[1], v[2], v[3]);
         }
       }
     });
   } else if (kind == K_KV) {
     bfu* KB = (bfu*)(ws + P_KB); bfu* VT = (bfu*)(ws + P_VT);
     epi_loop(acc, wr, wc, fq, [&](int rl, int cbl, const f32x4& v0, const f32x4& v1) {
-      const int r0 = brow + rl; const int b = r0 / SP, t0 = r0 % SP;
-      const float s0 = rs[rl], s1 = rs[rl + 1], s2 = rs[rl + 2], s3 = rs[rl + 3];
-      _Pragma("unroll") for (int n = 0; n < 2; ++n) {
-        const f32x4 v = n ? v1 : v0;
-        const int c = bcol + cbl + n * 16 + fr; const int h = c >> 7, w = c & 127;
-        if (w < 64) {
-          bfu* kp = KB + ((long)(b * 6 + h) * SP + t0) * 96 + w;
-          kp[0] = f2bf(v[0] * s0); kp[96] = f2bf(v[1] * s1); kp[192] = f2bf(v[2] * s2); kp[288] = f2bf(v[3] * s3);
-        } else {
-          *(uint2*)(VT + ((long)(b * 6 + h) * 64 + (w - 64)) * SP + t0) = make_uint2(pack2(v[0] * s0, v[1] * s1), pack2(v[2] * s2, v[3] * s3));
+      const int r0 = brow + rl; const int b = r0 >> 13, t0 = r0 & (SP - 1);
+      const int cg16 = bcol + cbl; const int h = cg16 >> 7;
+      if ((cg16 & 64) == 0) {
+        const float s = rs[rl + fl];
+        _Pragma("unroll") for (int n = 0; n < 2; ++n) {
+          const f32x4 v = quad_tr(n ? v1 : v0, o1, o2);
+          const int w = (cg16 & 127) + n * 16 + fc;
+          *(uint2*)(KB + ((long)(b * 6 + h) * SP + t0 + fl) * 96 + w) = make_uint2(pack2(v[0] * s, v[1] * s), pack2(v[2] * s, v[3] * s));
+        }
+      } else {
+        const float s0 = rs[rl], s1 = rs[rl + 1], s2 = rs[rl + 2], s3 = rs[rl + 3];
+        _Pragma("unroll") for (int n = 0; n < 2; ++n) {
+          const f32x4 v = n ? v1 : v0;
+          const int w = (cg16 & 63) + n * 16 + fr;
+          *(uint2*)(VT + ((long)(b * 6 + h) * 64 + w) * SP + t0) = make_uint2(pack2(v[0] * s0, v[1] * s1), pack2(v[2] * s2, v[3] * s3));
         }
       }
     });
   } else if (kind == K_GLU) {
-    const bfu* U = (const bfu*)(ws + (samp ? S_U : P_U)); bfu* MG = (bfu*)(ws + (samp ? S_MERGED : P_MERGED));
+    const bfu* U = (const bfu*)(ws + (samp ? S_ZS5 : P_ZS5)); bfu* MG = (bfu*)(ws + (samp ? S_MERGED : P_MERGED));
     const float* bgl = p.in[I_BGLU] + layer * 256;
     epi_loop(acc, wr, wc, fq, [&](int rl, int cbl, const f32x4& v0, const f32x4& v1) {
-      const int r0 = brow + rl;
+      const long r = brow + rl + fl;
       _Pragma("unroll") for (int n = 0; n < 2; ++n) {
-        const f32x4 v = n ? v1 : v0;
-        const int c = bcol + cbl + n * 16 + fr; const float bg = bgl[c];
-        _Pragma("unroll") for (int j = 0; j < 4; ++j) { const long r = r0 + j; const float z = bf2f(U[r * 256 + c]);
-          MG[r * 1024 + 384 + c] = f2bf(z * sigmoidf_(v[j] + bg)); }
+        const f32x4 v = quad_tr(n ? v1 : v0, o1, o2);
+        const int c = bcol + cbl + n * 16 + fc;
+        const float4 bg = *(const float4*)(bgl + c);
+        const uint2 zu = *(const uint2*)(U + r * 256 + c);
+        const float z0 = bf2f(zu.x & 0xffff), z1 = bf2f(zu.x >> 16), z2 = bf2f(zu.y & 0xffff), z3 = bf2f(zu.y >> 16);
+        *(uint2*)(MG + r * 1024 + 384 + c) = make_uint2(pack2(z0 * sigmoidf_(v[0] + bg.x), z1 * sigmoidf_(v[1] + bg.y)),
+                                                        pack2(z2 * sigmoidf_(v[2] + bg.z), z3 * sigmoidf_(v[3] + bg.w)));
       }
     });
   } else if (kind == K_RES1 || kind == K_RES2) {
     float* Z = (float*)(ws + (samp ? S_Z : (kind == K_RES1 ? P_Z1 : P_Z2)));
     const bfu* X = (const bfu*)(ws + (samp ? OFF_XS : OFF_X));
     epi_loop(acc, wr, wc, fq, [&](int rl, int cbl, const f32x4& v0, const f32x4& v1) {
-      const int r0 = brow + rl;
+      const long r = brow + rl + fl;
       _Pragma("unroll") for (int n = 0; n < 2; ++n) {
-        const f32x4 v = n ? v1 : v0;
-        const int c = bcol + cbl + n * 16 + fr;
-        _Pragma("unroll") for (int j = 0; j < 4; ++j) { const long r = r0 + j; Z[r * 1024 + c] = ALPHA * bf2f(X[r * 1024 + c]) + v[j]; }
+        const f32x4 v = quad_tr(n ? v1 : v0, o1, o2);
+        const int c = bcol + cbl + n * 16 + fc;
+        const uint2 xu = *(const uint2*)(X + r * 1024 + c);
+        *(float4*)(Z + r * 1024 + c) = make_float4(ALPHA * bf2f(xu.x & 0xffff) + v[0], ALPHA * bf2f(xu.x >> 16) + v[1],
+                                                   ALPHA * bf2f(xu.y & 0xffff) + v[2], ALPHA * bf2f(xu.y >> 16) + v[3]);
       }
     });
   } else if (kind == K_UP) {
     bfu* H = (bfu*)(ws + (samp ? S_HID : P_HID));
     epi_loop(acc, wr, wc, fq, [&](int rl, int cbl, const f32x4& v0, const f32x4& v1) {
-      const int r0 = brow + rl;
+      const long r = brow + rl + fl;
       _Pragma("unroll") for (int n = 0; n < 2; ++n) {
-        const f32x4 v = n ? v1 : v0;
-        const int c = bcol + cbl + n * 16 + fr;
-        _Pragma("unroll") for (int j = 0; j < 4; ++j) { const long r = r0 + j; const float x = fmaxf(v[j], 0.f); H[r * 4096 + c] = f2bf(x * x); }
+        const f32x4 v = quad_tr(n ? v1 : v0, o1, o2);
+        const int c = bcol + cbl + n * 16 + fc;
+        const float x0 = fmaxf(v[0], 0.f), x1 = fmaxf(v[1], 0.f), x2 = fmaxf(v[2], 0.f), x3 = fmaxf(v[3], 0.f);
+        *(uint2*)(H + r * 4096 + c) = make_uint2(pack2(x0 * x0, x1 * x1), pack2(x2 * x2, x3 * x3));
       }
     });
   } else {
     bfu* Q = (bfu*)(ws + (samp ? S_Q : P_Q));
     const float2* tab = (const float2*)(ws + OFF_TAB);
     epi_loop(acc, wr, wc, fq, [&](int rl, int cbl, const f32x4& v0, const f32x4& v1) {
-      const int r0 = brow + rl; const int cb = bcol + cbl;
+      const int cb = bcol + cbl;
       if (cb < 576) {
+        const int r = brow + rl + fl; const float s = rs[rl + fl];
         const bool rope = (cb % 96) == 64;
-        _Pragma("unroll") for (int j = 0; j < 4; ++j) {
-          const int r = r0 + j; const float s = rs[rl + j];
-          float a = v0[j] * s, b = v1[j] * s;
-          if (rope) { const int pos = (r % T) + (samp ? 4096 : 0); const float2 cs = tab[pos * 16 + fr];
-            const float a2 = a * cs.x - b * cs.y, b2 = b * cs.x + a * cs.y; a = a2; b = b2; }
-          Q[(long)r * 576 + cb + fr] = f2bf(a); Q[(long)r * 576 + cb + 16 + fr] = f2bf(b);
-        }
+        f32x4 a = quad_tr(v0, o1, o2), b = quad_tr(v1, o1, o2);
+        _Pragma("unroll") for (int k = 0; k < 4; ++k) { a[k] *= s; b[k] *= s; }
+        if (rope) { const int pos = (r & (T - 1)) + (samp ? 4096 : 0);
+          _Pragma("unroll") for (int k = 0; k < 4; ++k) { const float2 cs = tab[pos * 16 + fc + k];
+            const float a2 = a[k] * cs.x - b[k] * cs.y, b2 = b[k] * cs.x + a[k] * cs.y; a[k] = a2; b[k] = b2; } }
+        *(uint2*)(Q + (long)r * 576 + cb + fc) = make_uint2(pack2(a[0], a[1]), pack2(a[2], a[3]));
+        *(uint2*)(Q + (long)r * 576 + cb + 16 + fc) = make_uint2(pack2(b[0], b[1]), pack2(b[2], b[3]));
       }
     });
   }
@@ -388,7 +416,7 @@
     case K_PROJ: j.A = (const bfu*)(ws + (samp ? OFF_XS : OFF_X)); j.lda = 1024; j.Bt = (const bfu*)(wb + LW_WIN); j.ldb = 1024; j.N = 2048; j.K = 1024; break;
     case K_Q: j.A = (const bfu*)(ws + (samp ? S_QL : P_QL)); j.lda = 256; j.Bt = (const bfu*)(wb + LW_WQB); j.ldb = 256; j.N = 768; j.K = 256; break;
     case K_KV: j.A = (const bfu*)(ws + P_KVL); j.lda = 160; j.Bt = (const bfu*)(wb + LW_WKV); j.ldb = 128; j.N = 768; j.K = 128; break;
-    case K_GLU: j.A = (const bfu*)(ws + (samp ? S_U : P_U)); j.lda = 256; j.Bt = (const bfu*)(wb + LW_WGLU); j.ldb = 256; j.N = 256; j.K = 256; break;
+    case K_GLU: j.A = (const bfu*)(ws + (samp ? S_ZS5 : P_ZS5)); j.lda = 256; j.Bt = (const bfu*)(wb + LW_WGLU); j.ldb = 256; j.N = 256; j.K = 256; break;
     case K_RES1: j.A = (const bfu*)(ws + (samp ? S_MERGED : P_MERGED)); j.lda = 1024; j.Bt = (const bfu*)(wb + LW_WOUT); j.ldb = 1024; j.N = 1024; j.K = 1024; break;
     case K_UP: j.A = (const bfu*)(ws + (samp ? OFF_XS : OFF_X)); j.lda = 1024; j.Bt = (const bfu*)(wb + LW_WUP); j.ldb = 1024; j.N = 4096; j.K = 1024; break;
     default: j.A = (const bfu*)(ws + (samp ? S_HID : P_HID)); j.lda = 4096; j.Bt = (const bfu*)(wb + LW_WDN); j.ldb = 4096; j.N = 1024; j.K = 4096; break;
@@ -584,9 +612,10 @@
 DI void rwkv_scan_unit(const Params& pin, int layer, int samp, int unit, char* shm) {
   const Params p = relaunder(pin);
   const int tid = ltid(p), wave = tid >> 6, lane = tid & 63, rg = lane >> 4, cgi = lane & 15;
-  const int T = samp ? TS : SP; const int b = unit / 6, h = unit % 6;
-  const int row0 = wave * 8 + rg * 2, col0 = cgi * 4;
-  const bfu* RW = (const bfu*)(p.ws + (samp ? S_RW : P_RW)) + (long)unit * T * 384;
+  const int T = samp ? TS : SP; const int half = unit & 1, bh = unit >> 1; const int b = bh / 6, h = bh % 6;
+  const bool act = wave < 4;
+  const int row0 = half * 32 + (wave & 3) * 8 + rg * 2, col0 = cgi * 4;
+  const bfu* RW = (const bfu*)(p.ws + (samp ? S_RW : P_RW)) + (long)bh * T * 384;
   bfu* Y = (bfu*)(p.ws + (samp ? S_Y : P_Y)) + (long)b * T * 384 + h * 64;
   float S[2][4];
   if (samp) { const float* s0 = p.in[I_SRW] + ((size_t)(layer * 16 + b) * 6 + h) * 4096;
@@ -602,7 +631,7 @@
       *(float4*)(d + 4) = make_float4(bf2f(w[2] & 0xffff), bf2f(w[2] >> 16), bf2f(w[3] & 0xffff), bf2f(w[3] >> 16)); }
     __syncthreads();
     if (ch + 1 < nch) _Pragma("unroll") for (int i = 0; i < 3; ++i) st[i] = *(const uint4*)(RW + (long)(ch + 1) * 32 * 384 + (long)(tid + i * NT) * 8);
-    for (int s = 0; s < 32; ++s) {
+    if (act) for (int s = 0; s < 32; ++s) {
       const float* q = L + s * 384;
       const float4 d4 = *(const float4*)(q + col0), k4 = *(const float4*)(q + 64 + col0), kk4 = *(const float4*)(q + 128 + col0),
                    ka4 = *(const float4*)(q + 192 + col0), r4 = *(const float4*)(q + 256 + col0);
@@ -622,7 +651,7 @@
     }
   }
   float* so = p.out + (samp ? O_RWS : O_RWP) + ((size_t)(layer * (samp ? 16 : 8) + b) * 6 + h) * 4096;
-  _Pragma("unroll") for (int rr = 0; rr < 2; ++rr) *(float4*)(so + (row0 + rr) * 64 + col0) = make_float4(S[rr][0], S[rr][1], S[rr][2], S[rr][3]);
+  if (act) _Pragma("unroll") for (int rr = 0; rr < 2; ++rr) *(float4*)(so + (row0 + rr) * 64 + col0) = make_float4(S[rr][0], S[rr][1], S[rr][2], S[rr][3]);
   __syncthreads();
 }
 
@@ -652,7 +681,8 @@
   if (samp) { const float* s0 = p.in[I_SS5] + ((size_t)(layer * 16 + b) * 16 + g) * 128 + lane * 2; xr = s0[0]; xi = s0[1]; }
   char* wsm = shm + wave * 6144;
   float* ut = (float*)wsm; bfu* xt = (bfu*)(wsm + 1024);
-  bfu* U = (bfu*)(p.ws + (samp ? S_U : P_U)) + (long)b * T * 256 + g * 16;
+  const bfu* U = (const bfu*)(p.ws + (samp ? S_U : P_U)) + (long)b * T * 256 + g * 16;
+  bfu* ZO = (bfu*)(p.ws + (samp ? S_ZS5 : P_ZS5)) + (long)b * T * 256 + g * 16;
   uint4 un = make_uint4(0, 0, 0, 0);
   if (lane < 32) un = *(const uint4*)(U + (long)(lane >> 1) * 256 + (lane & 1) * 8);
   for (int t0 = 0; t0 < T; t0 += 16) {
@@ -680,7 +710,7 @@
       _Pragma("unroll") for (int r = 0; r < 4; ++r) { const int tk = tq * 4 + r;
         float y = acc[r] + Dd * ut[tk * 16 + ch];
         float z = 0.5f * y * (1.f + tanhf_(0.7978845608028654f * (y + 0.044715f * y * y * y)));
-        U[(long)(t0 + tk) * 256 + ch] = f2bf(z); } }
+        ZO[(long)(t0 + tk) * 256 + ch] = f2bf(z); } }
     __builtin_amdgcn_fence(__ATOMIC_RELEASE, "wavefront"); __builtin_amdgcn_wave_barrier(); __builtin_amdgcn_fence(__ATOMIC_ACQUIRE, "wavefront");
   }
   float* so = p.out + (samp ? O_S5S : O_S5P) + ((size_t)(layer * (samp ? 16 : 8) + b) * 16 + g) * 128 + lane * 2;
@@ -836,25 +866,33 @@
   const Params p = relaunder(pin);
   const int tidw = ltid(p); const int wave = tidw >> 6, lane = tidw & 63;
   const long total = (long)(MP + MS) * 6;
-  for (long u = (long)blockIdx.x * 8 + wave; u < total; u += (long)gridDim.x * 8) {
-    const int samp = u >= (long)MP * 6; const long uu = samp ? u - (long)MP * 6 : u;
-    const long r = uu / 6; const int h = (int)(uu % 6); const int T = samp ? TS : SP;
-    const long b = r / T, t = r % T; const int c = h * 64 + lane;
-    const bfu* Y = (const bfu*)(p.ws + (samp ? S_Y : P_Y)); const bfu* G = (const bfu*)(p.ws + (samp ? S_G : P_G));
-    const float* BON = (const float*)(p.ws + (samp ? S_BON : P_BON)); const bfu* RW = (const bfu*)(p.ws + (samp ? S_RW : P_RW));
-    const float y = bf2f(Y[r * 384 + c]);
-    const float mu = wave_sum(y) * (1.f / 64);
-    const float dv = y - mu;
-    const float var = wave_sum(dv * dv) * (1.f / 64);
-    const float v = bf2f(RW[((b * 6 + h) * T + t) * 384 + 320 + lane]);
-    float o = dv * rsqrtf(var + 64e-5f) * p.in[I_GNG][layer * 384 + c] + p.in[I_GNB][layer * 384 + c];
-    o = (o + BON[r * 6 + h] * v) * bf2f(G[r * 384 + c]);
-    bfu* MG = (bfu*)(p.ws + (samp ? S_MERGED : P_MERGED));
-    MG[r * 1024 + 640 + c] = f2bf(o);
-  }
-}
-
-DI void run_phase(const Params& p, int ph, char* shm) {
+  for (long u0 = ((long)blockIdx.x * 8 + wave) * 4; u0 < total; u0 += (long)gridDim.x * 8 * 4) {
+    float y[4], v[4], gg[4], bon[4]; long mgo[4]; int cc[4]; int sm[4];
+    _Pragma("unroll") for (int i = 0; i < 4; ++i) {
+      const long u = u0 + i;
+      const int samp = u >= (long)MP * 6; const long uu = samp ? u - (long)MP * 6 : u;
+      const long r = uu / 6; const int h = (int)(uu - r * 6); const int LT = samp ? 5 : 13; const int T = 1 << LT;
+      const long b = r >> LT, t = r & (T - 1); const int c = h * 64 + lane;
+      const bfu* Y = (const bfu*)(p.ws + (samp ? S_Y : P_Y)); const bfu* G = (const bfu*)(p.ws + (samp ? S_G : P_G));
+      const float* BON = (const float*)(p.ws + (samp ? S_BON : P_BON)); const bfu* RW = (const bfu*)(p.ws + (samp ? S_RW : P_RW));
+      y[i] = bf2f(Y[r * 384 + c]);
+      v[i] = bf2f(RW[((b * 6 + h) * T + t) * 384 + 320 + lane]);
+      gg[i] = bf2f(G[r * 384 + c]); bon[i] = BON[r * 6 + h];
+      mgo[i] = r * 1024 + 640 + c; cc[i] = c; sm[i] = samp;
+    }
+    _Pragma("unroll") for (int i = 0; i < 4; ++i) {
+      const float mu = wave_sum(y[i]) * (1.f / 64);
+      const float dv = y[i] - mu;
+      const float var = wave_sum(dv * dv) * (1.f / 64);
+      float o = dv * rsqrtf(var + 64e-5f) * p.in[I_GNG][layer * 384 + cc[i]] + p.in[I_GNB][layer * 384 + cc[i]];
+      o = (o + bon[i] * v[i]) * gg[i];
+      bfu* MG = (bfu*)(p.ws + (sm[i] ? S_MERGED : P_MERGED));
+      MG[mgo[i]] = f2bf(o);
+    }
+  }
+}
+
+DI void run_phase(const Params& p, int ph, int spos, char* shm) {
   if (ph == 0) { U_INIT(phase_init(p, shm)); return; }
   const int layer = (ph - 1) / 9, sub = (ph - 1) % 9;
   const int bid = blockIdx.x, G = gridDim.x;
@@ -883,19 +921,19 @@
       else U_CC(cache_conv_unit(p, layer, t - e6, shm));
     }
   } else if (sub == 2) {
-    unsigned* ctr = (unsigned*)(p.ws + OFF_CTL) + layer;
+    unsigned* ctr = (unsigned*)(p.ws + OFF_CTL) + spos;
     int* su = (int*)(shm + SHM_MAIN + 1024);
-    const int total = 48 + 16 + 16 + 1536 + 96 + 32;
+    const int total = 96 + 16 + 16 + 1536 + 192 + 32;
     while (true) {
       if (ltid(p) == 0) *su = (int)atomicAdd(ctr, 1u);
       __syncthreads();
       const int u = *su;
       __syncthreads();
       if (u >= total) break;
-      if (u < 48 || (u >= 1616 && u < 1712)) U_SCAN(rwkv_scan_unit(p, layer, u >= 48, u < 48 ? u : u - 1616, shm));
-      else if (u < 64 || u >= 1712) U_S5(s5_unit(p, layer, u >= 64, u < 64 ? u - 48 : u - 1712, shm));
-      else if (u < 80) U_AS(attn_sample_unit(p, layer, u - 64, shm));
-      else U_AP(attn_prompt_unit(p, u - 80, shm));
+      if (u < 96 || (u >= 1664 && u < 1856)) U_SCAN(rwkv_scan_unit(p, layer, u >= 96, u < 96 ? u : u - 1664, shm));
+      else if (u < 112 || u >= 1856) U_S5(s5_unit(p, layer, u >= 112, u < 112 ? u - 96 : u - 1856, shm));
+      else if (u < 128) U_AS(attn_sample_unit(p, layer, u - 112, shm));
+      else U_AP(attn_prompt_unit(p, u - 128, shm));
       __syncthreads();
     }
   } else if (sub == 3) {
@@ -907,16 +945,20 @@
   }
 }
 
-constexpr int NPHASE = 19;
+#ifndef SCHED_LIST
+#define SCHED_LIST 0, 1, 2, 3, 4, 5, 6, 7, 8, 9, 10, 11, 12, 13, 14, 15, 16, 17, 18
+#endif
+__constant__ int c_sched[] = {SCHED_LIST};
+constexpr int NSCHED = sizeof((int[]){SCHED_LIST}) / sizeof(int);
 
 __global__ void __launch_bounds__(NT) mega(Params p, int ph_lo, int ph_hi) {
   __shared__ __attribute__((aligned(16))) char shm[SHM_BYTES];
   p.wave = __builtin_amdgcn_readfirstlane((int)(threadIdx.x >> 6));
 #if MULTI
-  for (int ph = ph_lo; ph < ph_hi; ++ph) run_phase(p, ph, shm);
+  for (int i = ph_lo; i < ph_hi; ++i) run_phase(p, c_sched[i], i, shm);
 #else
   cg::grid_group grid = cg::this_grid();
-  for (int ph = ph_lo; ph < ph_hi; ++ph) { run_phase(p, ph, shm); if (ph + 1 < ph_hi) grid.sync(); }
+  for (int i = ph_lo; i < ph_hi; ++i) { run_phase(p, c_sched[i], i, shm); if (i + 1 < ph_hi) grid.sync(); }
 #endif
 }
 
@@ -927,7 +969,7 @@
   p.out = (float*)d_out; p.ws = (char*)d_ws;
   if (ws_size < WS_NEED) { fprintf(stderr, "workspace too small: %zu < %zu\n", ws_size, (size_t)WS_NEED); return; }
 #if MULTI
-  for (int ph = 0; ph < NPHASE; ++ph) {
+  for (int ph = 0; ph < NSCHED; ++ph) {
     hipLaunchKernelGGL(mega, dim3(256), dim3(NT), 0, stream, p, ph, ph + 1);
   }
 #else
@@ -940,7 +982,7 @@
     if (per_cu > 1) per_cu = 1;
     grid_blocks = cus * per_cu;
   }
-  int lo = 0, hi = NPHASE;
+  int lo = 0, hi = NSCHED;
   void* args[] = {&p, &lo, &hi};
   hipError_t e = hipLaunchCooperativeKernel((void*)mega, dim3(grid_blocks), dim3(NT), args, 0, stream);
   if (e != hipSuccess) fprintf(stderr, "cooperative launch failed: %s (grid %d)\n", hipGetErrorString(e), grid_blocks);
```

Measured after the change: 10.66 ms. 1.18x faster.
